# Optimization experiments

Measured on AMD Instinct MI355X. Metric: run time of the kernel, lower is better.

The kernel has to match this reference:

```python
"""One inference step (DEPTH layers) of a hybrid decoder trunk: Griffin-style parallel gated merge of
a causal multi-scale pooling mixer (PoolFormer) and a multi-scale retention mixer (RetNet), each
widened with a SiLU gate path, wrapped in sandwich RMSNorm and adaLN shift/scale/gate conditioning.

Inputs:
  x_prompt  (BATCH, SEQ, D_MODEL)           new sequences, positions 0..SEQ-1
  x_sample  (DEC_BATCH, DEC_SEQ, D_MODEL)   new tokens at positions PAST_LEN..PAST_LEN+DEC_SEQ-1
  state_pool (DEPTH, DEC_BATCH, POOL_BUF, D_POOL)       last 15 pooling-branch input rows
  state_ret  (DEPTH, DEC_BATCH, N_HEADS, HEAD_DK, HEAD_DV) retention recurrent state
  c_prompt (BATCH, D_MODEL), c_sample (DEC_BATCH, D_MODEL)  conditioning vectors
  weights (leading DEPTH axis)
Returns tuple:
  (y_prompt (BATCH, SEQ, D_MODEL),
   y_sample (DEC_BATCH, DEC_SEQ, D_MODEL),
   new_state_pool_prompt (DEPTH, BATCH, POOL_BUF, D_POOL),
   new_state_ret_prompt  (DEPTH, BATCH, N_HEADS, HEAD_DK, HEAD_DV),
   new_state_pool_sample (DEPTH, DEC_BATCH, POOL_BUF, D_POOL),
   new_state_ret_sample  (DEPTH, DEC_BATCH, N_HEADS, HEAD_DK, HEAD_DV))
"""
import jax, jax.numpy as jnp
from jax import lax

D_MODEL = 2048
BATCH = 4
SEQ = 2048
DEPTH = 1
DEC_BATCH = 128
DEC_SEQ = 1
PAST_LEN = 16384

D_POOL = D_MODEL // 2
POOL_WINDOWS = (2, 4, 8, 16)
POOL_GROUPS = len(POOL_WINDOWS)
POOL_GROUP_DIM = D_POOL // POOL_GROUPS
POOL_BUF = max(POOL_WINDOWS) - 1
N_HEADS = 8
HEAD_DK = D_MODEL // 16
HEAD_DV = D_MODEL // 8
D_QK = N_HEADS * HEAD_DK
D_V = N_HEADS * HEAD_DV
CHUNK = 128
ROPE_BASE = 10000.0
EPS = 1e-6
D_IN = 2 * D_POOL + 2 * D_QK + 2 * D_V
SPLITS = (D_POOL, 2 * D_POOL, 2 * D_POOL + D_QK, 2 * D_POOL + 2 * D_QK, 2 * D_POOL + 2 * D_QK + D_V)


def rmsnorm(x, g):
    xf = x.astype(jnp.float32)
    xf = xf * lax.rsqrt(jnp.mean(xf * xf, axis=-1, keepdims=True) + EPS)
    return xf * g.astype(jnp.float32)


def rotary(x, start):
    T = x.shape[1]
    half = HEAD_DK // 2
    inv = ROPE_BASE ** (-jnp.arange(half, dtype=jnp.float32) / half)
    pos = start + jnp.arange(T, dtype=jnp.float32)
    ang = pos[:, None] * inv[None, :]
    cos = jnp.cos(ang)[None, :, None, :]
    sin = jnp.sin(ang)[None, :, None, :]
    x1, x2 = x[..., :half], x[..., half:]
    return jnp.concatenate([x1 * cos - x2 * sin, x1 * sin + x2 * cos], axis=-1)


def pool_mixer(xa, buf, start, pool_w, pool_scale):
    B, T, _ = xa.shape
    P = POOL_BUF
    ext = jnp.concatenate([buf.astype(jnp.float32), xa.astype(jnp.float32)], axis=1)
    cs = jnp.concatenate([jnp.zeros((B, 1, D_POOL), jnp.float32), jnp.cumsum(ext, axis=1)], axis=1)
    pos = start + jnp.arange(T)
    outs = []
    for g, w in enumerate(POOL_WINDOWS):
        sl = slice(g * POOL_GROUP_DIM, (g + 1) * POOL_GROUP_DIM)
        win = cs[:, P + 1:P + 1 + T, sl] - cs[:, P + 1 - w:P + 1 - w + T, sl]
        cnt = jnp.minimum(pos + 1, w).astype(jnp.float32)[None, :, None]
        outs.append(win / cnt - ext[:, P:, sl])
    pooled = jnp.stack(outs, axis=2)
    mixed = jnp.einsum('btgc,gcd->btgd', pooled, pool_w).reshape(B, T, D_POOL) * pool_scale
    return mixed, ext[:, -POOL_BUF:]


def retention(q, k, v, S0):
    B, H, T, _ = q.shape
    C = min(CHUNK, T)
    NC = T // C
    lg = jnp.log1p(-jnp.power(2.0, -5.0 - jnp.arange(N_HEADS, dtype=jnp.float32)))
    idx = jnp.arange(C, dtype=jnp.float32)
    diff = idx[:, None] - idx[None, :]
    dmask = jnp.where(diff[None] >= 0, jnp.exp(jnp.maximum(diff, 0.0)[None] * lg[:, None, None]), 0.0)
    q_dec = jnp.exp((idx + 1.0)[None, :] * lg[:, None])[..., None]
    k_dec = jnp.exp((C - 1.0 - idx)[None, :] * lg[:, None])[..., None]
    chunk_dec = jnp.exp(C * lg)[:, None, None]

    def to_chunks(a):
        return jnp.moveaxis(a.reshape(B, H, NC, C, a.shape[-1]), 2, 0)

    def step(S, inp):
        qc, kc, vc = inp
        scores = jnp.einsum('bhld,bhmd->bhlm', qc, kc) * dmask
        o = jnp.einsum('bhlm,bhmv->bhlv', scores, vc) + jnp.einsum('bhld,bhdv->bhlv', qc * q_dec, S)
        S = chunk_dec * S + jnp.einsum('bhld,bhlv->bhdv', kc * k_dec, vc)
        return S, o

    S, o = lax.scan(step, S0, (to_chunks(q), to_chunks(k), to_chunks(v)))
    o = jnp.moveaxis(o, 0, 2).reshape(B, H, T, HEAD_DV)
    return o, S


def mixer_layer(x, c, buf, S0, start, ada_w, ada_b, g_pre, g_post, w_in, pool_w, pool_scale,
                gn_g, w_a_proj, w_b_proj, w_merge, b_merge, w_out):
    B, T, _ = x.shape
    mod = jax.nn.silu(c.astype(jnp.float32)) @ ada_w + ada_b
    shift, scale, gate = jnp.split(mod, 3, axis=-1)
    h = rmsnorm(x, g_pre) * (1.0 + scale[:, None]) + shift[:, None]
    z = h @ w_in
    a_x, a_g, q, k, v, b_g = jnp.split(z, SPLITS, axis=-1)
    y_a, new_buf = pool_mixer(a_x, buf, start, pool_w, pool_scale)
    y_a = y_a * jax.nn.silu(a_g)
    q = rotary(q.reshape(B, T, N_HEADS, HEAD_DK), start)
    k = rotary(k.reshape(B, T, N_HEADS, HEAD_DK), start) * (HEAD_DK ** -0.5)
    v = v.reshape(B, T, N_HEADS, HEAD_DV)
    o, S = retention(q.transpose(0, 2, 1, 3), k.transpose(0, 2, 1, 3), v.transpose(0, 2, 1, 3),
                     S0.astype(jnp.float32))
    o = o.transpose(0, 2, 1, 3)
    mu = jnp.mean(o, axis=-1, keepdims=True)
    var = jnp.mean(jnp.square(o - mu), axis=-1, keepdims=True)
    o = (o - mu) * lax.rsqrt(var + EPS) * gn_g
    y_b = o.reshape(B, T, D_V) * jax.nn.silu(b_g)
    ya = y_a @ w_a_proj
    yb = y_b @ w_b_proj
    gates = jax.nn.sigmoid(h @ w_merge + b_merge)
    g_a, g_b = jnp.split(gates, 2, axis=-1)
    out = rmsnorm((g_a * ya + g_b * yb) @ w_out, g_post)
    y = x.astype(jnp.float32) + gate[:, None] * out
    return y.astype(x.dtype), new_buf.astype(buf.dtype), S.astype(S0.dtype)


def setup_inputs(seed: int = 0) -> dict:
    key = jax.random.key(seed)
    ks = jax.random.split(key, 20)
    f32 = jnp.float32
    nrm = lambda k, shape, s: jax.random.normal(k, shape, f32) * s
    D = D_MODEL
    return {
        'x_prompt': nrm(ks[0], (BATCH, SEQ, D), 1.0),
        'x_sample': nrm(ks[1], (DEC_BATCH, DEC_SEQ, D), 1.0),
        'state_pool': nrm(ks[2], (DEPTH, DEC_BATCH, POOL_BUF, D_POOL), 1.0),
        'state_ret': nrm(ks[3], (DEPTH, DEC_BATCH, N_HEADS, HEAD_DK, HEAD_DV), 0.5),
        'c_prompt': nrm(ks[4], (BATCH, D), 1.0),
        'c_sample': nrm(ks[5], (DEC_BATCH, D), 1.0),
        'ada_w': nrm(ks[6], (DEPTH, D, 3 * D), 0.5 * D ** -0.5),
        'ada_b': nrm(ks[7], (DEPTH, 3 * D), 0.02),
        'g_pre': 1.0 + nrm(ks[8], (DEPTH, D), 0.02),
        'g_post': 1.0 + nrm(ks[9], (DEPTH, D), 0.02),
        'w_in': nrm(ks[10], (DEPTH, D, D_IN), D ** -0.5),
        'pool_w': nrm(ks[11], (DEPTH, POOL_GROUPS, POOL_GROUP_DIM, POOL_GROUP_DIM), POOL_GROUP_DIM ** -0.5),
        'pool_scale': 1.0 + nrm(ks[12], (DEPTH, D_POOL), 0.02),
        'gn_g': 1.0 + nrm(ks[13], (DEPTH, N_HEADS, HEAD_DV), 0.02),
        'w_a_proj': nrm(ks[14], (DEPTH, D_POOL, D), D_POOL ** -0.5),
        'w_b_proj': nrm(ks[15], (DEPTH, D_V, D), D_V ** -0.5),
        'w_merge': nrm(ks[16], (DEPTH, D, 2 * D), D ** -0.5),
        'b_merge': nrm(ks[17], (DEPTH, 2 * D), 0.02),
        'w_out': nrm(ks[18], (DEPTH, D, D), D ** -0.5),
    }


def reference(x_prompt, x_sample, state_pool, state_ret, c_prompt, c_sample, ada_w, ada_b, g_pre, g_post,
              w_in, pool_w, pool_scale, gn_g, w_a_proj, w_b_proj, w_merge, b_merge, w_out):
    xp, xs = x_prompt, x_sample
    pool_p, ret_p, pool_s, ret_s = [], [], [], []
    for l in range(DEPTH):
        params = (ada_w[l], ada_b[l], g_pre[l], g_post[l], w_in[l], pool_w[l], pool_scale[l], gn_g[l],
                  w_a_proj[l], w_b_proj[l], w_merge[l], b_merge[l], w_out[l])
        buf0 = jnp.zeros((xp.shape[0], POOL_BUF, D_POOL), state_pool.dtype)
        S00 = jnp.zeros((xp.shape[0], N_HEADS, HEAD_DK, HEAD_DV), state_ret.dtype)
        xp, bp, sp = mixer_layer(xp, c_prompt, buf0, S00, 0, *params)
        xs, bs, ss = mixer_layer(xs, c_sample, state_pool[l], state_ret[l], PAST_LEN, *params)
        pool_p.append(bp)
        ret_p.append(sp)
        pool_s.append(bs)
        ret_s.append(ss)
    new_pool_prompt = jnp.stack(pool_p, axis=0)
    new_ret_prompt = jnp.stack(ret_p, axis=0)
    new_pool_sample = jnp.stack(pool_s, axis=0)
    new_ret_sample = jnp.stack(ret_s, axis=0)
    return (xp, xs, new_pool_prompt, new_ret_prompt, new_pool_sample, new_ret_sample)
```

## Files before the change

kernel.hip:

```cpp
#include <hip/hip_runtime.h>
#include <cstdio>
#include <cstdint>

#ifndef PH_MASK
#define PH_MASK 255
#endif
#ifndef REP_PHASE
#define REP_PHASE -1
#define REP_N 1
#endif
#ifndef MK_N_LAUNCHES
#define MK_N_LAUNCHES 1
#endif

namespace pg8 {
#define PG8_LAS __attribute__((address_space(3)))
typedef unsigned short bf16_t;
typedef short bf16x8 __attribute__((ext_vector_type(8)));
typedef float f32x4 __attribute__((ext_vector_type(4)));
typedef unsigned u32x4 __attribute__((ext_vector_type(4)));
typedef unsigned u32x2 __attribute__((ext_vector_type(2)));
constexpr int BM = 256, BK = 64, HALF = 128, HTB = HALF * BK * 2  , STAGE_BYTES = 8 * HTB, NXCD = 8, WGM = 8;

__host__ __device__ __forceinline__ int lds_byte(int r, int c) { const int st = (r >> 4) * 2 + (c >> 5), rr = r & 15, cc = c & 31, ob = rr * 64 + cc * 2; return st * 1024 + (ob ^ (((ob >> 9) & 1) << 5)); }
__host__ __device__ __forceinline__ void stage_rc(int b, int& R, int& C) { const int st = b / 1024, sb = b % 1024, swz = sb ^ (((sb >> 9) & 1) << 5); R = (st >> 1) * 16 + swz / 64; C = (st & 1) * 32 + (swz % 64) / 2; }
__host__ __device__ __forceinline__ int perm32(int rho) { const int n = rho >> 4, i = rho & 15; return 8 * (i >> 2) + 4 * n + (i & 3); }

struct Unit { int pm, pn; };
struct Gemm { const bf16_t* A; const bf16_t* Bt; int K, lda, ldb, a_pn_bytes; };

struct StaticOrder {
    int nM, nN, nwg, G, c;
    __host__ __device__ void init(int M, int N, int G_, int c_) { nM = M / BM; nN = N / BM; nwg = nM * nN; G = G_; c = c_; }
    __host__ __device__ bool next(int i, Unit& u) const {
        const long L = (long)i * G + c; if (L >= nwg) return false;
        int wgid = (int)L; { const int q = nwg / NXCD, r = nwg % NXCD, xcd = wgid % NXCD, off = wgid / NXCD; wgid = (xcd < r ? xcd * (q + 1) : r * (q + 1) + (xcd - r) * q) + off; }
        const int nig = WGM * nN, gid = wgid / nig, fm = gid * WGM, gsz = (nM - fm) < WGM ? (nM - fm) : WGM;
        u.pm = fm + ((wgid % nig) % gsz); u.pn = (wgid % nig) / gsz; return true;
    }
};

__device__ __forceinline__ unsigned cvt_pk_bf16(float lo, float hi) { unsigned r; asm volatile("v_cvt_pk_bf16_f32 %0, %1, %2" : "=v"(r) : "v"(lo), "v"(hi)); return r; }
__device__ __forceinline__ float bf_lo(unsigned w) { return __uint_as_float(w << 16); }
__device__ __forceinline__ float bf_hi(unsigned w) { return __uint_as_float(w & 0xffff0000u); }
__device__ __forceinline__ float sigmoidf_(float v) { return __builtin_amdgcn_rcpf(1.0f + __builtin_amdgcn_exp2f(-1.4426950408889634f * v)); }


template <class Epi, class Sched, bool ALIGN_EPI = false, bool SP2 = false>
__device__ __forceinline__ void gemm_phase(PG8_LAS unsigned char* lds, const Gemm g, const Sched& S, const Epi& E, const int tid) {
    const int wid = __builtin_amdgcn_readfirstlane(tid >> 6), lane = tid & 63, wr = wid >> 2, wc = wid & 3, fr = lane & 15, fq = lane >> 4;
    const int K = g.K, nt = K / BK;
    unsigned voffA[2], voffB[2];
#pragma unroll
    for (int i = 0; i < 2; ++i) { int R, C; stage_rc(tid * 16 + i * 8192, R, C); const int Rb = Epi::PERM ? ((R & ~31) + perm32(R & 31)) : R;
        voffA[i] = (unsigned)(R * g.lda + C) * 2u; voffB[i] = (unsigned)(Rb * g.ldb + C) * 2u; }
    const size_t kstep = (size_t)(BK * 2);
    const size_t hstepA = (size_t)HALF * g.lda * 2, hstepB = (size_t)HALF * g.ldb * 2;
    const size_t tstepA = 2 * hstepA, tstepB = 2 * hstepB;
    const unsigned ldsw = (unsigned)wid * 1024u;
    const int aoff = lds_byte(wr * 64 + fr, fq * 8), boff = lds_byte(wc * 32 + fr, fq * 8);
#define PG8_SA(b, h) (((b) * 2 + (h)) * HTB)
#define PG8_SB(b, h) ((4 + (b) * 2 + (h)) * HTB)
#define PG8_STAGE(bufoff, gbase, voff) do { _Pragma("unroll") for (int _i = 0; _i < 2; ++_i) \
        __builtin_amdgcn_global_load_lds((const unsigned*)((const char*)(gbase) + (voff)[_i]), (PG8_LAS unsigned*)(lds + (bufoff) + ldsw + _i * 8192), 16, 0, 0); } while (0)
#define PG8_LDA(dst, b, h) do { _Pragma("unroll") for (int m = 0; m < 4; ++m) _Pragma("unroll") for (int k = 0; k < 2; ++k) dst[m][k] = *(const PG8_LAS bf16x8*)(lds + PG8_SA(b, h) + aoff + m * 2048 + k * 1024); } while (0)
#define PG8_LDB(dst, b, h) do { _Pragma("unroll") for (int n = 0; n < 2; ++n) _Pragma("unroll") for (int k = 0; k < 2; ++k) dst[n][k] = *(const PG8_LAS bf16x8*)(lds + PG8_SB(b, h) + boff + n * 2048 + k * 1024); } while (0)
#define PG8_MMA(ai, bj, At, Bt) do { __builtin_amdgcn_s_setprio(1); _Pragma("unroll") for (int m = 0; m < 4; ++m) _Pragma("unroll") for (int n = 0; n < 2; ++n) _Pragma("unroll") for (int k = 0; k < 2; ++k) \
        acc[ai][bj][m][n] = __builtin_amdgcn_mfma_f32_16x16x32_bf16(Bt[n][k], At[m][k], acc[ai][bj][m][n], 0, 0, 0); __builtin_amdgcn_s_setprio(0); } while (0)
#define PG8_WAIT_V(n) asm volatile("s_waitcnt vmcnt(" #n ")" ::: "memory")
#define PG8_WAIT_L(n) asm volatile("s_waitcnt lgkmcnt(" #n ")" ::: "memory")
#define PG8_BAR __builtin_amdgcn_s_barrier()
#define PG8_SCHED __builtin_amdgcn_sched_barrier(0)
    Unit cur, nxt; int ui = 0;
    if (!S.next(0, cur)) return;
    f32x4 acc[2][2][4][2];
#pragma unroll
    for (int a = 0; a < 2; ++a)
#pragma unroll
        for (int b = 0; b < 2; ++b)
#pragma unroll
            for (int m = 0; m < 4; ++m)
#pragma unroll
                for (int n = 0; n < 2; ++n) acc[a][b][m][n] = (f32x4){0.f, 0.f, 0.f, 0.f};
    bf16x8 At[4][2], B0[2][2], B1[2][2];
    const char* cA = (const char*)g.A + (size_t)cur.pm * tstepA + (size_t)cur.pn * g.a_pn_bytes; const char* cB = (const char*)g.Bt + (size_t)cur.pn * tstepB;
    if constexpr (SP2) {
        PG8_STAGE(PG8_SB(0, 0), cB, voffB); PG8_STAGE(PG8_SB(0, 1), cB + hstepB, voffB); PG8_STAGE(PG8_SA(0, 0), cA, voffA); PG8_STAGE(PG8_SA(0, 1), cA + hstepA, voffA);
        if (wr == 1) PG8_BAR;
        PG8_WAIT_V(2); PG8_BAR;
        PG8_STAGE(PG8_SB(1, 0), cB + kstep, voffB); PG8_STAGE(PG8_SA(1, 0), cA + kstep, voffA); PG8_STAGE(PG8_SB(1, 1), cB + hstepB + kstep, voffB);
        PG8_WAIT_V(6); PG8_BAR;
    } else {
        PG8_STAGE(PG8_SB(0, 0), cB, voffB); PG8_STAGE(PG8_SA(0, 0), cA, voffA); PG8_STAGE(PG8_SB(0, 1), cB + hstepB, voffB); PG8_STAGE(PG8_SA(0, 1), cA + hstepA, voffA);
        if (wr == 1) PG8_BAR;
        PG8_WAIT_V(4); PG8_BAR;
        PG8_STAGE(PG8_SB(1, 0), cB + kstep, voffB); PG8_STAGE(PG8_SA(1, 0), cA + kstep, voffA); PG8_STAGE(PG8_SB(1, 1), cB + hstepB + kstep, voffB);
        PG8_WAIT_V(6); PG8_BAR;
    }
    for (;;) {
        const bool has_next = S.next(ui + 1, nxt);
        const char* nA = has_next ? (const char*)g.A + (size_t)nxt.pm * tstepA + (size_t)nxt.pn * g.a_pn_bytes : cA; const char* nB = has_next ? (const char*)g.Bt + (size_t)nxt.pn * tstepB : cB;
        for (int t = 0; t < nt; t += 2) {
            if constexpr (Epi::MID_T > 0) { if (t == Epi::MID_T) {
#pragma unroll
                for (int ai = 0; ai < 2; ++ai)
#pragma unroll
                    for (int bj = 0; bj < 2; ++bj) E.template mid<4>(acc[ai][bj], cur.pm * BM + ai * HALF + wr * 64 + fr, cur.pn * BM + bj * HALF + wc * 32, fq); } }
            const bool last = (t == nt - 2);
            const char* a1 = cA + (size_t)(t + 1) * kstep;
            const char* a2 = last ? nA : cA + (size_t)(t + 2) * kstep; const char* b2 = last ? nB : cB + (size_t)(t + 2) * kstep;
            const char* a3 = a2 + kstep; const char* b3 = b2 + kstep;
            if constexpr (SP2) {
            PG8_LDB(B0, 0, 0); PG8_LDB(B1, 0, 1); PG8_SCHED; PG8_LDA(At, 0, 0); PG8_STAGE(PG8_SA(1, 1), a1 + hstepA, voffA);
            PG8_WAIT_V(8); PG8_WAIT_L(0); PG8_BAR; PG8_MMA(0, 0, At, B0); PG8_MMA(0, 1, At, B1); PG8_BAR; PG8_SCHED;
            PG8_LDA(At, 0, 1); PG8_STAGE(PG8_SB(0, 0), b2, voffB); PG8_STAGE(PG8_SB(0, 1), b2 + hstepB, voffB); PG8_STAGE(PG8_SA(0, 0), a2, voffA);
            PG8_WAIT_V(8); PG8_WAIT_L(0); PG8_BAR; PG8_MMA(1, 0, At, B0); PG8_MMA(1, 1, At, B1); PG8_BAR; PG8_SCHED;
            PG8_LDB(B0, 1, 0); PG8_LDB(B1, 1, 1); PG8_SCHED; PG8_LDA(At, 1, 0); PG8_STAGE(PG8_SA(0, 1), a2 + hstepA, voffA);
            PG8_WAIT_V(8); PG8_WAIT_L(0); PG8_BAR; PG8_MMA(0, 0, At, B0); PG8_MMA(0, 1, At, B1); PG8_BAR; PG8_SCHED;
            PG8_LDA(At, 1, 1); PG8_STAGE(PG8_SB(1, 0), b3, voffB); PG8_STAGE(PG8_SB(1, 1), b3 + hstepB, voffB); PG8_STAGE(PG8_SA(1, 0), a3, voffA);
            PG8_WAIT_V(8); PG8_WAIT_L(0); PG8_BAR; PG8_MMA(1, 0, At, B0); PG8_MMA(1, 1, At, B1); PG8_BAR; PG8_SCHED;
            } else {
            PG8_LDB(B0, 0, 0); PG8_SCHED; PG8_LDA(At, 0, 0); PG8_STAGE(PG8_SA(1, 1), a1 + hstepA, voffA);
            PG8_WAIT_L(8); PG8_BAR; PG8_WAIT_L(0); PG8_MMA(0, 0, At, B0); PG8_BAR; PG8_SCHED;
            PG8_LDB(B1, 0, 1); PG8_STAGE(PG8_SB(0, 0), b2, voffB);
            PG8_BAR; PG8_WAIT_L(0); PG8_MMA(0, 1, At, B1); PG8_BAR;
            PG8_LDA(At, 0, 1); PG8_STAGE(PG8_SA(0, 0), a2, voffA);
            PG8_BAR; PG8_WAIT_L(0); PG8_MMA(1, 0, At, B0); PG8_BAR; PG8_SCHED;
            PG8_STAGE(PG8_SB(0, 1), b2 + hstepB, voffB);
            PG8_WAIT_V(6); PG8_BAR; PG8_MMA(1, 1, At, B1); PG8_BAR;
            PG8_LDB(B0, 1, 0); PG8_SCHED; PG8_LDA(At, 1, 0); PG8_STAGE(PG8_SA(0, 1), a2 + hstepA, voffA);
            PG8_WAIT_L(8); PG8_BAR; PG8_WAIT_L(0); PG8_MMA(0, 0, At, B0); PG8_BAR; PG8_SCHED;
            PG8_LDB(B1, 1, 1); PG8_STAGE(PG8_SB(1, 0), b3, voffB);
            PG8_BAR; PG8_WAIT_L(0); PG8_MMA(0, 1, At, B1); PG8_BAR;
            PG8_LDA(At, 1, 1); PG8_STAGE(PG8_SA(1, 0), a3, voffA);
            PG8_BAR; PG8_WAIT_L(0); PG8_MMA(1, 0, At, B0); PG8_BAR; PG8_SCHED;
            PG8_STAGE(PG8_SB(1, 1), b3 + hstepB, voffB);
            PG8_WAIT_V(6); PG8_BAR; PG8_MMA(1, 1, At, B1); PG8_BAR;
            }
        }
        if constexpr (ALIGN_EPI) { if (wr == 0) PG8_BAR; }
#pragma unroll
        for (int ai = 0; ai < 2; ++ai)
#pragma unroll
            for (int bj = 0; bj < 2; ++bj) E.template core<4>(acc[ai][bj], cur.pm * BM + ai * HALF + wr * 64 + fr, cur.pn * BM + bj * HALF + wc * 32, fq);
        if (!has_next) break;
#pragma unroll
        for (int a = 0; a < 2; ++a)
#pragma unroll
            for (int b = 0; b < 2; ++b)
#pragma unroll
                for (int m = 0; m < 4; ++m)
#pragma unroll
                    for (int n = 0; n < 2; ++n) acc[a][b][m][n] = (f32x4){0.f, 0.f, 0.f, 0.f};
        cur = nxt; cA = nA; cB = nB; ++ui;
        if constexpr (ALIGN_EPI) { if (wr == 1) PG8_BAR; }
    }
    PG8_WAIT_V(0);
    if constexpr (!ALIGN_EPI) { if (wr == 0) PG8_BAR; }
    PG8_BAR;
#undef PG8_SA
#undef PG8_SB
#undef PG8_STAGE
#undef PG8_LDA
#undef PG8_LDB
#undef PG8_MMA
#undef PG8_WAIT_V
#undef PG8_WAIT_L
#undef PG8_BAR
#undef PG8_SCHED
}

template <class Epi>
__device__ __forceinline__ void sgemm_phase(PG8_LAS unsigned char* lds, const Gemm g, const int row_base, const int n_units, const int first, const int stride, const Epi& E, const int tid) {
    const int wid = __builtin_amdgcn_readfirstlane(tid >> 6), lane = tid & 63, wr = wid >> 1, wc = wid & 1, fr = lane & 15, fq = lane >> 4;
    const int nt = g.K / BK;
    unsigned voffA[2], voffB;
#pragma unroll
    for (int i = 0; i < 2; ++i) { int R, C; stage_rc(tid * 16 + i * 8192, R, C); voffA[i] = (unsigned)(R * g.lda + C) * 2u;
        if (i == 0) { const int Rb = Epi::PERM ? ((R & ~31) + perm32(R & 31)) : R; voffB = (unsigned)(Rb * g.ldb + C) * 2u; } }
    const unsigned ldsw = (unsigned)wid * 1024u;
    const int aoff = lds_byte(wr * 32 + fr, fq * 8), boff = 16384 + lds_byte(wc * 32 + fr, fq * 8);
    constexpr int SLOT = 24576;
#define SG_STAGE(slot, pa, pb) do { \
        __builtin_amdgcn_global_load_lds((const unsigned*)((pa) + voffA[0]), (PG8_LAS unsigned*)(lds + (slot) * SLOT + ldsw), 16, 0, 0); \
        __builtin_amdgcn_global_load_lds((const unsigned*)((pa) + voffA[1]), (PG8_LAS unsigned*)(lds + (slot) * SLOT + ldsw + 8192), 16, 0, 0); \
        __builtin_amdgcn_global_load_lds((const unsigned*)((pb) + voffB), (PG8_LAS unsigned*)(lds + (slot) * SLOT + 16384 + ldsw), 16, 0, 0); } while (0)
    const char* cA = (const char*)g.A;
    for (int ui = first; ui < n_units; ui += stride) {
        const char* cB = (const char*)g.Bt + (size_t)ui * 64 * g.ldb * 2;
        f32x4 acc[2][2];
#pragma unroll
        for (int m = 0; m < 2; ++m)
#pragma unroll
            for (int n = 0; n < 2; ++n) acc[m][n] = (f32x4){0.f, 0.f, 0.f, 0.f};
        SG_STAGE(0, cA, cB); SG_STAGE(1, cA + 128, cB + 128); SG_STAGE(2, cA + 256, cB + 256);
        for (int t = 0; t < nt; ++t) {
            if constexpr (Epi::MID_T > 0) { if (t == Epi::MID_T) E.template mid<2>(acc, row_base + wr * 32 + fr, ui * 64 + wc * 32, fq); }
            asm volatile("s_waitcnt vmcnt(6)" ::: "memory"); __builtin_amdgcn_s_barrier();
            { const int tn = (t + 3 < nt) ? t + 3 : nt - 1; const int sl = (t + 3) & 3; SG_STAGE(sl, cA + (size_t)tn * 128, cB + (size_t)tn * 128); }
            const PG8_LAS unsigned char* sp = lds + (t & 3) * SLOT;
            bf16x8 At[2][2], Bt[2][2];
#pragma unroll
            for (int m = 0; m < 2; ++m)
#pragma unroll
                for (int k = 0; k < 2; ++k) At[m][k] = *(const PG8_LAS bf16x8*)(sp + aoff + m * 2048 + k * 1024);
#pragma unroll
            for (int n = 0; n < 2; ++n)
#pragma unroll
                for (int k = 0; k < 2; ++k) Bt[n][k] = *(const PG8_LAS bf16x8*)(sp + boff + n * 2048 + k * 1024);
            asm volatile("s_waitcnt lgkmcnt(0)" ::: "memory");
            __builtin_amdgcn_sched_barrier(0);
#pragma unroll
            for (int m = 0; m < 2; ++m)
#pragma unroll
                for (int n = 0; n < 2; ++n)
#pragma unroll
                    for (int k = 0; k < 2; ++k) acc[m][n] = __builtin_amdgcn_mfma_f32_16x16x32_bf16(Bt[n][k], At[m][k], acc[m][n], 0, 0, 0);
        }
        asm volatile("s_waitcnt vmcnt(0)" ::: "memory"); __builtin_amdgcn_s_barrier();
        E.template core<2>(acc, row_base + wr * 32 + fr, ui * 64 + wc * 32, fq);
    }
#undef SG_STAGE
}
}

constexpr int NWAVES = 8;
constexpr int DM = 2048, MP = 8192, MS = 128, SEQ = 2048, MT = 8448;
constexpr int DPOOL = 1024, NH = 8, DK = 128, DV = 256, DIN = 8192, LDZ = 12288, LDY = 3072;
constexpr int ZC_AX = 0, ZC_AG = 1024, ZC_Q = 2048, ZC_K = 3072, ZC_V = 4096, ZC_BG = 6144, ZC_GA = 8192, ZC_GB = 10240;
constexpr float EPS = 1e-6f;
constexpr int PAST = 16384;
constexpr size_t O_YP = 0, O_YS = 16777216, O_PP = 17039360, O_RP = 17100800, O_PS = 18149376, O_RS = 20115456;

constexpr size_t MiB = 1u << 20;
constexpr size_t WS_CTL = 0, CTL_ZERO_BYTES = 1 * MiB;
constexpr size_t WS_ROPE = 1 * MiB;
constexpr size_t WS_MOD = 3 * MiB;
constexpr size_t WS_SS = 7 * MiB;
constexpr size_t WS_WCAT = 16 * MiB;
constexpr size_t WS_WAB = 64 * MiB;
constexpr size_t WS_WOUT = 76 * MiB;
constexpr size_t WS_POOLW = 84 * MiB;
constexpr size_t WS_H = 96 * MiB;
constexpr size_t WS_Z = 130 * MiB;
constexpr size_t WS_YAB = 328 * MiB;
constexpr size_t WS_POOLED = 378 * MiB;
constexpr size_t WS_SN = 396 * MiB;
constexpr size_t WS_MB = 428 * MiB;
constexpr size_t WS_END = 462 * MiB;
constexpr int CW_BAR = 4096;

constexpr int RING_OFF = 0, RING_BYTES = 131072;
constexpr int LDSCTL_OFF = RING_BYTES, MISC_OFF = LDSCTL_OFF + 320;
constexpr int STAT_OFF = RING_BYTES + 1024;
constexpr int LDS_BYTES = 147456;

#define GAS __attribute__((address_space(1)))
#define LAS __attribute__((address_space(3)))
typedef unsigned short bf16;
typedef unsigned v4u __attribute__((ext_vector_type(4)));
typedef unsigned v2u __attribute__((ext_vector_type(2)));
typedef float f32x4 __attribute__((ext_vector_type(4)));
typedef float f32x16 __attribute__((ext_vector_type(16)));
typedef short bf16x8 __attribute__((ext_vector_type(8)));
typedef short s16x4 __attribute__((ext_vector_type(4)));
typedef GAS unsigned gu32;
#define RLX_AGENT __ATOMIC_RELAXED, __HIP_MEMORY_SCOPE_AGENT
#define LDS_WAIT() asm volatile("s_waitcnt lgkmcnt(0)" ::: "memory")
#define VM_WAIT() asm volatile("s_waitcnt vmcnt(0)" ::: "memory")
__device__ __forceinline__ unsigned f2bf(float f) { unsigned u = __builtin_bit_cast(unsigned, f); return (u + 0x7fffu + ((u >> 16) & 1u)) >> 16; }
__device__ __forceinline__ unsigned pk2(float lo, float hi) { return f2bf(lo) | (f2bf(hi) << 16); }
__device__ __forceinline__ float bflo(unsigned w) { return __uint_as_float(w << 16); }
__device__ __forceinline__ float bfhi(unsigned w) { return __uint_as_float(w & 0xffff0000u); }
__device__ __forceinline__ float bf1(bf16 b) { return __uint_as_float((unsigned)b << 16); }
__device__ __forceinline__ float silu_(float v) { return v * __builtin_amdgcn_rcpf(1.0f + __builtin_amdgcn_exp2f(-1.4426950408889634f * v)); }
__device__ __forceinline__ float wave_sum(float v) {
#pragma unroll
    for (int o = 1; o < 64; o <<= 1) v += __shfl_xor(v, o);
    return v;
}
__device__ __forceinline__ float lg2gamma(int h) {
    const float t[8] = {-0.04580368961312479f, -0.02272007650008353f, -0.011315313227834146f, -0.005646563141142063f, -0.0028205190623786626f, -0.0014095702546713536f, -0.0007046129765893727f, -0.0003522634716290214f};
    float r = t[0];
#pragma unroll
    for (int i = 1; i < 8; ++i) r = (h == i) ? t[i] : r;
    return r;
}

__device__ __forceinline__ int fresh_lane() { unsigned m_ = ~0u; asm volatile("" : "+s"(m_)); return (int)__builtin_amdgcn_mbcnt_hi(m_, __builtin_amdgcn_mbcnt_lo(m_, 0u)); }
#define XB_TMO      128
#define XB_XCNT(j)  (256  + 64 * (j))
#define XB_XSUB(j)  (1280 + 64 * (j))
#define XB_XGEN(j)  (2304 + 64 * (j))
#define XB_TOP      3328
#define XB_TOPGEN   3392
#define XCD_BAR_WORDS 3456
#define XB_SPIN_CAP (1u << 18)
__device__ __forceinline__ unsigned xb_ld(unsigned* p)              { return __hip_atomic_load(p, __ATOMIC_RELAXED, __HIP_MEMORY_SCOPE_AGENT); }
__device__ __forceinline__ unsigned xb_add(unsigned* p, unsigned v) { return __hip_atomic_fetch_add(p, v, __ATOMIC_RELAXED, __HIP_MEMORY_SCOPE_AGENT); }
__device__ __forceinline__ unsigned xb_xcc_id() { return (unsigned)__builtin_amdgcn_s_getreg((3 << 11) | 20) & 0xFu; }
#define XB_SPIN(cond, bar) do { unsigned _sp = 0; while (cond) { __builtin_amdgcn_s_sleep(1); \
    if ((++_sp & 255u) == 0u) { if (xb_ld(&(bar)[XB_TMO])) break; if (_sp > XB_SPIN_CAP) { atomicAdd(&(bar)[XB_TMO], 1u); break; } } } } while (0)
struct XcdBarrier { unsigned* bar; unsigned x; volatile LAS unsigned* st; int wave; };
__device__ __forceinline__ XcdBarrier xcd_barrier_post(unsigned* bar, volatile LAS unsigned* st, int wave) {
    XcdBarrier b; b.bar = bar; b.x = xb_xcc_id(); b.st = st; b.wave = wave;
    if (wave == 0 && fresh_lane() == 0) (void)xb_add(&bar[XB_XCNT(b.x)], 1u);
    return b;
}
__device__ __forceinline__ void xcd_barrier_complete(unsigned* bar, unsigned x, unsigned& nloc, unsigned& nx) {
    const unsigned G = gridDim.x * gridDim.y * gridDim.z;
    unsigned sum, cnt, mine, sp = 0u;
    for (;;) {
        sum = 0u; cnt = 0u; mine = 0u;
#pragma unroll
        for (unsigned j = 0; j < 16; ++j) { const unsigned c = xb_ld(&bar[XB_XCNT(j)]); sum += c; cnt += (c > 0u) ? 1u : 0u; mine = (j == x) ? c : mine; }
        if (sum == G) break;
        __builtin_amdgcn_s_sleep(1);
        if ((++sp & 255u) == 0u) { if (xb_ld(&bar[XB_TMO])) break; if (sp > XB_SPIN_CAP) { atomicAdd(&bar[XB_TMO], 1u); break; } }
    }
    nloc = mine > 0u ? mine : 1u; nx = cnt > 0u ? cnt : 1u;
}
__device__ __forceinline__ void xcd_barrier(const XcdBarrier& b) {
    asm volatile("s_waitcnt vmcnt(0)" ::: "memory");
    __syncthreads();
    if (b.wave == 0 && fresh_lane() == 0) {
        unsigned* bar = b.bar;
        __builtin_amdgcn_s_waitcnt(0);
        unsigned nloc = b.st[0], nx = b.st[1];
        if (nloc == 0u) { xcd_barrier_complete(bar, b.x, nloc, nx); b.st[0] = nloc; b.st[1] = nx; }
        const unsigned old = xb_add(&bar[XB_XSUB(b.x)], 1u);
        const unsigned gen = old / nloc;
        if (old + 1u == (gen + 1u) * nloc) {
            __builtin_amdgcn_fence(__ATOMIC_RELEASE, "agent");
            asm volatile("s_waitcnt vmcnt(0)" ::: "memory");
            const unsigned og = xb_add(&bar[XB_TOP], 1u);
            const unsigned tg = og / nx;
            if (og + 1u == (tg + 1u) * nx) xb_add(&bar[XB_TOPGEN], 1u);
            else XB_SPIN(xb_ld(&bar[XB_TOPGEN]) == tg, bar);
            __builtin_amdgcn_fence(__ATOMIC_ACQUIRE, "agent");
            xb_add(&bar[XB_XGEN(b.x)], 1u);
            asm volatile("s_waitcnt vmcnt(0)" ::: "memory");
        } else {
            XB_SPIN(xb_ld(&bar[XB_XGEN(b.x)]) == gen, bar);
            __builtin_amdgcn_fence(__ATOMIC_ACQUIRE, "agent");
            asm volatile("s_waitcnt vmcnt(0)" ::: "memory");
        }
    }
    __syncthreads();
}

struct Frame {
    LAS unsigned char* lds;
    volatile LAS unsigned* MISC;
    gu32* ctl;
    int tid, lane, wave;
    int vcu, G;
    const float *x_p, *x_s, *st_pool, *st_ret, *c_p, *c_s, *ada_w, *ada_b, *g_pre, *g_post, *w_in, *pool_w, *pool_scale, *gn_g, *w_a, *w_b, *w_merge, *b_merge, *w_out;
    float* out;
    float *ropec, *ropes, *mod, *ss;
    bf16 *Wcat, *Wab, *Wout, *PoolW, *H, *Z, *YAB, *POOLED, *SN, *MB;
};

struct EpiZ {
    static constexpr bool PERM = true; static constexpr int MID_T = 0;
    bf16* Z; const float* bmerge; const float* ropec; const float* ropes; float* out_pp; float* out_ps;
    template <int NM> __device__ __forceinline__ void core(const pg8::f32x4 (&a)[NM][2], int row0, int cs, int fq) const {
        using namespace pg8;
        if (cs >= ZC_Q && cs < ZC_V) {
            const float ksc = (cs >= ZC_K) ? 0.08838834764831845f : 1.0f;
            const int j0 = 16 * ((cs & 127) >> 5) + 4 * fq, hb = cs & ~127;
#pragma unroll
            for (int m = 0; m < NM; ++m) {
                const int row = row0 + m * 16; const int pos = row < MP ? (row & (SEQ - 1)) : SEQ;
                const f32x4 c4 = *(const f32x4*)(ropec + pos * 64 + j0), s4 = *(const f32x4*)(ropes + pos * 64 + j0);
                bf16* rowp = Z + (size_t)row * LDZ + hb + j0;
                const f32x4 v0 = a[m][0], v1 = a[m][1];
                const f32x4 o1 = (v0 * c4 - v1 * s4) * ksc, o2 = (v0 * s4 + v1 * c4) * ksc;
                u32x2 w1, w2; w1.x = cvt_pk_bf16(o1[0], o1[1]); w1.y = cvt_pk_bf16(o1[2], o1[3]); w2.x = cvt_pk_bf16(o2[0], o2[1]); w2.y = cvt_pk_bf16(o2[2], o2[3]);
                *(u32x2*)rowp = w1; *(u32x2*)(rowp + 64) = w2;
            }
            return;
        }
        const int act = (cs >= ZC_GA) ? 2 : (((cs >= ZC_AG && cs < ZC_Q) || (cs >= ZC_BG)) ? 1 : 0);
        const int col = cs + 8 * fq;
        f32x4 bv[2];
#pragma unroll
        for (int n = 0; n < 2; ++n) bv[n] = (act == 2) ? *(const f32x4*)(bmerge + (col - ZC_GA) + 4 * n) : (f32x4){0.f, 0.f, 0.f, 0.f};
#pragma unroll
        for (int m = 0; m < NM; ++m) {
            const int row = row0 + m * 16;
            f32x4 v0 = a[m][0] + bv[0], v1 = a[m][1] + bv[1];
            if (act == 1) {
#pragma unroll
                for (int e = 0; e < 4; ++e) { v0[e] = silu_(v0[e]); v1[e] = silu_(v1[e]); }
            } else if (act == 2) {
#pragma unroll
                for (int e = 0; e < 4; ++e) { v0[e] = sigmoidf_(v0[e]); v1[e] = sigmoidf_(v1[e]); }
            }
            u32x4 w; w.x = cvt_pk_bf16(v0[0], v0[1]); w.y = cvt_pk_bf16(v0[2], v0[3]); w.z = cvt_pk_bf16(v1[0], v1[1]); w.w = cvt_pk_bf16(v1[2], v1[3]);
            *(u32x4*)(Z + (size_t)row * LDZ + col) = w;
            if (cs < ZC_AG) {
                if (row < MP) { const int t = row & (SEQ - 1); if (t >= SEQ - 15) { float* o = out_pp + ((size_t)((row >> 11) * 15 + (t - (SEQ - 15)))) * DPOOL + col; *(f32x4*)o = v0; *(f32x4*)(o + 4) = v1; } }
                else if (row < MP + MS) { float* o = out_ps + ((size_t)((row - MP) * 15 + 14)) * DPOOL + col; *(f32x4*)o = v0; *(f32x4*)(o + 4) = v1; }
            }
        }
    }
    template <int NM> __device__ __forceinline__ void mid(pg8::f32x4 (&)[NM][2], int, int, int) const {}
};
struct EpiPool {
    static constexpr bool PERM = true; static constexpr int MID_T = 0;
    bf16* Y; const bf16* Z; const float* pscale;
    template <int NM> __device__ __forceinline__ void core(const pg8::f32x4 (&a)[NM][2], int row0, int cs, int fq) const {
        using namespace pg8;
        const int col = cs + 8 * fq;
        const f32x4 ps0 = *(const f32x4*)(pscale + col), ps1 = *(const f32x4*)(pscale + col + 4);
#pragma unroll
        for (int m = 0; m < NM; ++m) {
            const int row = row0 + m * 16;
            const u32x4 g = *(const u32x4*)(Z + (size_t)row * LDZ + ZC_AG + col);
            f32x4 v0 = a[m][0] * ps0, v1 = a[m][1] * ps1;
            v0[0] *= bf_lo(g.x); v0[1] *= bf_hi(g.x); v0[2] *= bf_lo(g.y); v0[3] *= bf_hi(g.y);
            v1[0] *= bf_lo(g.z); v1[1] *= bf_hi(g.z); v1[2] *= bf_lo(g.w); v1[3] *= bf_hi(g.w);
            u32x4 w; w.x = cvt_pk_bf16(v0[0], v0[1]); w.y = cvt_pk_bf16(v0[2], v0[3]); w.z = cvt_pk_bf16(v1[0], v1[1]); w.w = cvt_pk_bf16(v1[2], v1[3]);
            *(u32x4*)(Y + (size_t)row * LDY + col) = w;
        }
    }
    template <int NM> __device__ __forceinline__ void mid(pg8::f32x4 (&)[NM][2], int, int, int) const {}
};
struct EpiMerge {
    static constexpr bool PERM = true; static constexpr int MID_T = 16;
    bf16* O; const bf16* Z;
    template <int NM> __device__ __forceinline__ void mid(pg8::f32x4 (&a)[NM][2], int row0, int cs, int fq) const {
        using namespace pg8;
        const bf16* zb = Z + (size_t)row0 * LDZ + ZC_GA + cs + 8 * fq;
        asm volatile("" : "+v"(zb));
#pragma unroll
        for (int m = 0; m < NM; ++m) {
            const bf16* zr = zb + (size_t)(m * 16) * LDZ;
            const u32x4 ga = *(const u32x4*)zr, gb = *(const u32x4*)(zr + (ZC_GB - ZC_GA));
            f32x4& v0 = a[m][0]; f32x4& v1 = a[m][1];
            v0[0] *= bf_lo(ga.x) * __builtin_amdgcn_rcpf(bf_lo(gb.x)); v0[1] *= bf_hi(ga.x) * __builtin_amdgcn_rcpf(bf_hi(gb.x)); v0[2] *= bf_lo(ga.y) * __builtin_amdgcn_rcpf(bf_lo(gb.y)); v0[3] *= bf_hi(ga.y) * __builtin_amdgcn_rcpf(bf_hi(gb.y));
            v1[0] *= bf_lo(ga.z) * __builtin_amdgcn_rcpf(bf_lo(gb.z)); v1[1] *= bf_hi(ga.z) * __builtin_amdgcn_rcpf(bf_hi(gb.z)); v1[2] *= bf_lo(ga.w) * __builtin_amdgcn_rcpf(bf_lo(gb.w)); v1[3] *= bf_hi(ga.w) * __builtin_amdgcn_rcpf(bf_hi(gb.w));
            if (m & 1) asm volatile("" ::: "memory");
        }
    }
    template <int NM> __device__ __forceinline__ void core(const pg8::f32x4 (&a)[NM][2], int row0, int cs, int fq) const {
        using namespace pg8;
        const int col = cs + 8 * fq;
#pragma unroll
        for (int m = 0; m < NM; ++m) {
            const int row = row0 + m * 16;
            const u32x4 g = *(const u32x4*)(Z + (size_t)row * LDZ + ZC_GB + col);
            f32x4 v0 = a[m][0], v1 = a[m][1];
            v0[0] *= bf_lo(g.x); v0[1] *= bf_hi(g.x); v0[2] *= bf_lo(g.y); v0[3] *= bf_hi(g.y);
            v1[0] *= bf_lo(g.z); v1[1] *= bf_hi(g.z); v1[2] *= bf_lo(g.w); v1[3] *= bf_hi(g.w);
            u32x4 w; w.x = cvt_pk_bf16(v0[0], v0[1]); w.y = cvt_pk_bf16(v0[2], v0[3]); w.z = cvt_pk_bf16(v1[0], v1[1]); w.w = cvt_pk_bf16(v1[2], v1[3]);
            *(u32x4*)(O + (size_t)row * DM + col) = w;
        }
    }
};
struct EpiOut {
    static constexpr bool PERM = false; static constexpr int MID_T = 0;
    float* out; float* ss;
    template <int NM> __device__ __forceinline__ void core(const pg8::f32x4 (&a)[NM][2], int row0, int cs, int fq) const {
        using namespace pg8;
#pragma unroll
        for (int m = 0; m < NM; ++m) {
            const int row = row0 + m * 16;
            float s = 0.f;
#pragma unroll
            for (int n = 0; n < 2; ++n) { const f32x4 v = a[m][n]; s += (v[0] * v[0] + v[1] * v[1]) + (v[2] * v[2] + v[3] * v[3]); }
            s += __shfl_xor(s, 16); s += __shfl_xor(s, 32);
            if (fq == 0) ss[(size_t)row * 64 + (cs >> 5)] = s;
            if (row < MP + MS) {
                float* rowp = out + (row < MP ? O_YP + (size_t)row * DM : O_YS + (size_t)(row - MP) * DM) + cs + 4 * fq;
#pragma unroll
                for (int n = 0; n < 2; ++n) *(f32x4*)(rowp + n * 16) = a[m][n];
            }
        }
    }
    template <int NM> __device__ __forceinline__ void mid(pg8::f32x4 (&)[NM][2], int, int, int) const {}
};

__device__ __forceinline__ int rot_row(int n) { const int L = n & 127, hf = L >> 6, j = L & 63; return (n & ~127) + 32 * (j >> 4) + 8 * ((j >> 2) & 3) + 4 * hf + (j & 3); }
__device__ __forceinline__ void p0_transpose_item(const float* W, int N, bf16* WT, int ldw, int row_off, int koff, int rot_lo, int rot_hi, LAS float* scr, int item, int lane) {
    const int nblk = N / 32, kb = item / nblk, nb = item % nblk, k0 = 64 * kb, n0 = 32 * nb;
#pragma unroll 8
    for (int i = 0; i < 32; ++i) { const int kk = 2 * i + (lane >> 5); scr[kk * 33 + (lane & 31)] = __builtin_nontemporal_load(W + (size_t)(k0 + kk) * N + n0 + (lane & 31)); }
    LDS_WAIT(); asm volatile("" ::: "memory");
    const int c = lane & 7;
#pragma unroll
    for (int j = 0; j < 4; ++j) { const int n = (lane >> 3) + 8 * j; const LAS float* s = scr + (8 * c) * 33 + n;
        v4u o; o.x = pk2(s[0 * 33], s[1 * 33]); o.y = pk2(s[2 * 33], s[3 * 33]); o.z = pk2(s[4 * 33], s[5 * 33]); o.w = pk2(s[6 * 33], s[7 * 33]);
        int nn = n0 + n; if (nn >= rot_lo && nn < rot_hi) nn = rot_row(nn);
        *(GAS v4u*)(WT + (size_t)(row_off + nn) * ldw + koff + k0 + 8 * c) = o; }
    LDS_WAIT(); asm volatile("" ::: "memory");
}
__device__ __forceinline__ void p0_mod_item(Frame& F, int strip) {
    const int n0 = strip * 32, lane = F.lane, fr = lane & 15, fq = lane >> 4, wave = F.wave;
    f32x4 acc[9][2];
#pragma unroll
    for (int a = 0; a < 9; ++a) { acc[a][0] = (f32x4){0.f, 0.f, 0.f, 0.f}; acc[a][1] = (f32x4){0.f, 0.f, 0.f, 0.f}; }
    for (int ks = 0; ks < 8; ++ks) {
        const int k0 = wave * 256 + ks * 32 + 8 * fq;
        bf16x8 bfr[2];
#pragma unroll
        for (int nt = 0; nt < 2; ++nt) {
            float w[8];
#pragma unroll
            for (int j = 0; j < 8; ++j) w[j] = __builtin_nontemporal_load(F.ada_w + (size_t)(k0 + j) * 6144 + n0 + 16 * nt + fr);
            v4u p; p.x = pk2(w[0], w[1]); p.y = pk2(w[2], w[3]); p.z = pk2(w[4], w[5]); p.w = pk2(w[6], w[7]);
            bfr[nt] = __builtin_bit_cast(bf16x8, p);
        }
#pragma unroll
        for (int mt = 0; mt < 9; ++mt) {
            const int row = 16 * mt + fr;
            f32x4 a0 = (f32x4){0.f, 0.f, 0.f, 0.f}, a1 = a0;
            if (row < 132) { const float* cp = (row < 4 ? F.c_p + (size_t)row * DM : F.c_s + (size_t)(row - 4) * DM) + k0; a0 = *(const f32x4*)cp; a1 = *(const f32x4*)(cp + 4); }
            v4u p; p.x = pk2(silu_(a0[0]), silu_(a0[1])); p.y = pk2(silu_(a0[2]), silu_(a0[3])); p.z = pk2(silu_(a1[0]), silu_(a1[1])); p.w = pk2(silu_(a1[2]), silu_(a1[3]));
            const bf16x8 afr = __builtin_bit_cast(bf16x8, p);
            acc[mt][0] = __builtin_amdgcn_mfma_f32_16x16x32_bf16(afr, bfr[0], acc[mt][0], 0, 0, 0);
            acc[mt][1] = __builtin_amdgcn_mfma_f32_16x16x32_bf16(afr, bfr[1], acc[mt][1], 0, 0, 0);
        }
    }
    LAS float* red = (LAS float*)F.lds;
    for (int w = 0; w < 8; ++w) {
        if (wave == w) {
#pragma unroll
            for (int mt = 0; mt < 9; ++mt)
#pragma unroll
                for (int nt = 0; nt < 2; ++nt)
#pragma unroll
                    for (int r = 0; r < 4; ++r) { const int idx = (16 * mt + 4 * fq + r) * 32 + 16 * nt + fr; if (w == 0) red[idx] = acc[mt][nt][r]; else red[idx] += acc[mt][nt][r]; }
        }
        __syncthreads();
    }
    for (int i = F.tid; i < 132 * 32; i += NWAVES * 64) { const int r = i >> 5, cc = i & 31; F.mod[(size_t)r * 6144 + n0 + cc] = red[i] + F.ada_b[n0 + cc]; }
    __syncthreads();
}
__device__ __forceinline__ void rope_entry(int prow, int i, float* cosT, float* sinT) {
    double th = 1.0, bs = 0.8659643233600653;
    for (int e = i; e; e >>= 1) { if (e & 1) th *= bs; bs *= bs; }
    const double t2 = th * th; double c = 1.0, s = th, tc = 1.0, ts = th;
#pragma unroll 1
    for (int n = 1; n <= 12; ++n) { tc *= -t2 / (double)((2 * n - 1) * (2 * n)); c += tc; ts *= -t2 / (double)((2 * n) * (2 * n + 1)); s += ts; }
    const int pos = prow < SEQ ? prow : PAST;
    double rc = 1.0, rs = 0.0, bc = c, bn = s;
    for (int e = pos; e; e >>= 1) { if (e & 1) { const double t = rc * bc - rs * bn; rs = rc * bn + rs * bc; rc = t; } const double t = bc * bc - bn * bn; bn = 2.0 * bc * bn; bc = t; }
    cosT[prow * 64 + i] = (float)rc; sinT[prow * 64 + i] = (float)rs;
}
__device__ __forceinline__ void p0_prologue(Frame& F) {
    if (F.vcu < 192) for (int s = F.vcu; s < 192; s += F.G) p0_mod_item(F, s);
    LAS float* scr = (LAS float*)(F.lds + RING_OFF + F.wave * 16384);
    const int gw = F.vcu * NWAVES + F.wave, NGW = F.G * NWAVES;
    constexpr int I_IN = 32 * 256, I_MG = 32 * 128, I_A = 16 * 64, I_B = 32 * 64, I_O = 32 * 64, I_P = 4 * 8;
    constexpr int NITEMS = I_IN + I_MG + I_A + I_B + I_O + 4 * I_P;
    for (int it = gw; it < NITEMS; it += NGW) {
        int r = it;
        if (r < I_IN) { p0_transpose_item(F.w_in, DIN, F.Wcat, DM, 0, 0, ZC_Q, ZC_V, scr, r, F.lane); continue; } r -= I_IN;
        if (r < I_MG) { p0_transpose_item(F.w_merge, 4096, F.Wcat, DM, DIN, 0, 0, 0, scr, r, F.lane); continue; } r -= I_MG;
        if (r < I_A) { p0_transpose_item(F.w_a, DM, F.Wab, LDY, 0, 0, 0, 0, scr, r, F.lane); continue; } r -= I_A;
        if (r < I_B) { p0_transpose_item(F.w_b, DM, F.Wab, LDY, 0, 1024, 0, 0, scr, r, F.lane); continue; } r -= I_B;
        if (r < I_O) { p0_transpose_item(F.w_out, DM, F.Wout, DM, 0, 0, 0, 0, scr, r, F.lane); continue; } r -= I_O;
        { const int g = r / I_P; p0_transpose_item(F.pool_w + (size_t)g * 65536, 256, F.PoolW, 256, g * 256, 0, 0, 0, scr, r % I_P, F.lane); }
    }
    const int gt = F.vcu * (NWAVES * 64) + F.tid, NGT = F.G * NWAVES * 64;
    for (int e = gt; e < 2049 * 64; e += NGT) rope_entry(e >> 6, e & 63, F.ropec, F.ropes);
}

__device__ __forceinline__ void h_row(Frame& F, const float* xrow, const float* modrow, bf16* orow) {
    const GAS f32x4* xr = (const GAS f32x4*)xrow + F.lane;
    f32x4 v[8]; float s = 0.f;
#pragma unroll
    for (int j = 0; j < 8; ++j) { v[j] = xr[64 * j]; s += (v[j].x * v[j].x + v[j].y * v[j].y) + (v[j].z * v[j].z + v[j].w * v[j].w); }
    const float rstd = 1.0f / sqrtf(wave_sum(s) * (1.0f / DM) + EPS);
    GAS v2u* o8 = (GAS v2u*)orow + F.lane;
#pragma unroll
    for (int j = 0; j < 8; ++j) {
        const int col = 4 * F.lane + 256 * j;
        const f32x4 g = *(const f32x4*)(F.g_pre + col), sh = *(const f32x4*)(modrow + col), sc = *(const f32x4*)(modrow + DM + col);
        const f32x4 o = v[j] * rstd * g * (sc + 1.0f) + sh;
        v2u w; w.x = pk2(o.x, o.y); w.y = pk2(o.z, o.w); o8[64 * j] = w;
    }
}

__device__ __forceinline__ unsigned off_a(unsigned row, unsigned ch) { return 2048u * (row >> 3) + 512u * (ch >> 2) + 64u * (row & 7) + 16u * ((ch & 3) ^ ((row >> 2) & 3)); }
struct RowA { unsigned e, d; };
struct TrA { unsigned t0, t1; };
__device__ __forceinline__ RowA row_addr(unsigned lane) { RowA r; r.e = off_a(lane & 31, lane >> 5); r.d = off_a(lane & 31, 2 + (lane >> 5)) - r.e; return r; }
__device__ __forceinline__ TrA tr_addr(unsigned lane) { const unsigned h = lane >> 5, blk = (lane >> 4) & 1, q = (lane & 15) >> 2, p = lane & 3; TrA t;
    t.t0 = off_a(8 * h + q, 2 * blk + (p >> 1)) + 8 * (p & 1); t.t1 = off_a(8 * h + 4 + q, 2 * blk + (p >> 1)) + 8 * (p & 1); return t; }
__device__ __forceinline__ bf16x8 frag_row(const LAS unsigned char* img, const RowA& ra, int s) { return *(const LAS bf16x8*)(img + (ra.e + (unsigned)(s & 1) * ra.d + 512u * (unsigned)(s >> 1))); }
__device__ __forceinline__ bf16x8 frag_tr(const LAS unsigned char* img, const TrA& ta, int c, int ks) {
    const s16x4 lo = __builtin_bit_cast(s16x4, __builtin_amdgcn_ds_read_tr16_b64_v4i16((LAS s16x4*)(img + ta.t0 + 512 * c + 4096 * ks)));
    const s16x4 hi = __builtin_bit_cast(s16x4, __builtin_amdgcn_ds_read_tr16_b64_v4i16((LAS s16x4*)(img + ta.t1 + 512 * c + 4096 * ks)));
    return __builtin_shufflevector(lo, hi, 0, 1, 2, 3, 4, 5, 6, 7);
}
#define MFMA32(a, b, c) __builtin_amdgcn_mfma_f32_32x32x16_bf16((a), (b), (c), 0, 0, 0)
__device__ __forceinline__ int crow(int reg, int h) { return (reg & 3) + 8 * (reg >> 2) + 4 * h; }

__device__ __forceinline__ void ret_ab_unit(Frame& F, int unit) {
    const int bh = unit >> 3, dh = (unit >> 2) & 1, dq = unit & 3, b = bh >> 3, h = bh & 7, lane = fresh_lane(), wave = F.wave, hh = lane >> 5, tid_ = wave * 64 + lane;
    const float lg = lg2gamma(h);
    const float cdec = __builtin_amdgcn_exp2f(128.0f * lg);
    const int di = wave & 1, dj = (wave >> 1) & 1;
    const TrA ta = tr_addr(lane);
    f32x16 acc;
#pragma unroll
    for (int e = 0; e < 16; ++e) acc[e] = 0.f;
    const bf16* Zb = F.Z + (size_t)(b * SEQ) * LDZ;
    v4u r0[4], r1[4];
#define AB_LOAD(c, R) do { _Pragma("unroll") for (int i = 0; i < 2; ++i) { const int n = tid_ + 512 * i, row = n >> 3, ch = n & 7; const bf16* rp = Zb + (size_t)((c) * 128 + row) * LDZ; \
        R[i] = *(const GAS v4u*)(rp + ZC_K + h * DK + dh * 64 + ch * 8); R[2 + i] = *(const GAS v4u*)(rp + ZC_V + h * DV + dq * 64 + ch * 8); } } while (0)
#define AB_STORE(buf, R) do { _Pragma("unroll") for (int i = 0; i < 2; ++i) { const int n = tid_ + 512 * i, row = n >> 3, ch = n & 7; \
        const float d = __builtin_amdgcn_exp2f((float)(127 - row) * lg); v4u kk = R[i]; \
        kk.x = pk2(bflo(kk.x) * d, bfhi(kk.x) * d); kk.y = pk2(bflo(kk.y) * d, bfhi(kk.y) * d); kk.z = pk2(bflo(kk.z) * d, bfhi(kk.z) * d); kk.w = pk2(bflo(kk.w) * d, bfhi(kk.w) * d); \
        const unsigned o = (unsigned)(buf) * 65536u + (unsigned)(row >> 5) * 8192u + off_a(row & 31, ch); \
        *(LAS v4u*)(F.lds + o) = kk; *(LAS v4u*)(F.lds + 32768u + o) = R[2 + i]; } } while (0)
#define AB_STEP(c, RC, RN) do { \
        if ((c) + 2 < 16) AB_LOAD((c) + 2, RC); \
        if (wave < 4) { \
            if ((c) > 0) { v4u w0, w1; w0.x = pk2(acc[0], acc[1]); w0.y = pk2(acc[2], acc[3]); w0.z = pk2(acc[4], acc[5]); w0.w = pk2(acc[6], acc[7]); \
                w1.x = pk2(acc[8], acc[9]); w1.y = pk2(acc[10], acc[11]); w1.z = pk2(acc[12], acc[13]); w1.w = pk2(acc[14], acc[15]); \
                bf16* sn = F.SN + ((((size_t)(bh * 16 + (c)) * 32 + (2 * dh + di) * 8 + (2 * dq + dj)) * 64 + lane) * 16); \
                *(GAS v4u*)sn = w0; *(GAS v4u*)(sn + 8) = w1; } \
            _Pragma("unroll") for (int e = 0; e < 16; ++e) acc[e] *= cdec; \
            const LAS unsigned char* kb = F.lds + ((c) & 1) * 65536; const LAS unsigned char* vb = kb + 32768; \
            _Pragma("unroll") for (int kk = 0; kk < 8; ++kk) acc = MFMA32(frag_tr(kb + (kk >> 1) * 8192, ta, di, kk & 1), frag_tr(vb + (kk >> 1) * 8192, ta, dj, kk & 1), acc); \
        } \
        if ((c) + 1 < 16) AB_STORE(((c) + 1) & 1, RN); \
        __syncthreads(); } while (0)
    AB_LOAD(0, r0); AB_LOAD(1, r1); AB_STORE(0, r0); __syncthreads();
#pragma unroll 1
    for (int c = 0; c < 16; c += 2) { AB_STEP(c, r0, r1); AB_STEP(c + 1, r1, r0); }
#undef AB_LOAD
#undef AB_STORE
#undef AB_STEP
    if (wave < 4) {
        float* so = F.out + O_RP + (size_t)bh * (DK * DV);
        const int dv = 64 * dq + 32 * dj + (lane & 31);
#pragma unroll
        for (int e = 0; e < 16; ++e) so[(size_t)(64 * dh + 32 * di + crow(e, hh)) * DV + dv] = acc[e];
    }
}

__device__ __forceinline__ void pooled_prompt(Frame& F, int it0, int it1) {
    for (int it = it0 + F.tid; it < it1; it += NWAVES * 64) {
        const int row = it >> 7, q = it & 127, t = row & (SEQ - 1), w = 2 << (q >> 5), cnt = (t + 1 < w) ? t + 1 : w;
        const bf16* p = F.Z + (size_t)row * LDZ + ZC_AX + q * 8;
        v4u x[16];
#pragma unroll
        for (int j = 0; j < 16; ++j) x[j] = (j < cnt) ? *(const GAS v4u*)(p - (size_t)j * LDZ) : (v4u){0u, 0u, 0u, 0u};
        float s[8] = {0.f, 0.f, 0.f, 0.f, 0.f, 0.f, 0.f, 0.f};
#pragma unroll
        for (int j = 0; j < 16; ++j) { s[0] += bflo(x[j].x); s[1] += bfhi(x[j].x); s[2] += bflo(x[j].y); s[3] += bfhi(x[j].y); s[4] += bflo(x[j].z); s[5] += bfhi(x[j].z); s[6] += bflo(x[j].w); s[7] += bfhi(x[j].w); }
        const float inv = 1.0f / (float)cnt;
        const float a[8] = {bflo(x[0].x), bfhi(x[0].x), bflo(x[0].y), bfhi(x[0].y), bflo(x[0].z), bfhi(x[0].z), bflo(x[0].w), bfhi(x[0].w)};
        v4u o; o.x = pk2(s[0] * inv - a[0], s[1] * inv - a[1]); o.y = pk2(s[2] * inv - a[2], s[3] * inv - a[3]); o.z = pk2(s[4] * inv - a[4], s[5] * inv - a[5]); o.w = pk2(s[6] * inv - a[6], s[7] * inv - a[7]);
        *(GAS v4u*)(F.POOLED + (size_t)row * DPOOL + q * 8) = o;
    }
}
__device__ __forceinline__ void pooled_sample(Frame& F, int it0, int it1) {
    for (int it = it0 + F.tid; it < it1; it += NWAVES * 64) {
        const int bs = it >> 7, q = it & 127, w = 2 << (q >> 5);
        const v4u x = *(const GAS v4u*)(F.Z + (size_t)(MP + bs) * LDZ + ZC_AX + q * 8);
        float a[8] = {bflo(x.x), bfhi(x.x), bflo(x.y), bfhi(x.y), bflo(x.z), bfhi(x.z), bflo(x.w), bfhi(x.w)}, s[8];
#pragma unroll
        for (int e = 0; e < 8; ++e) s[e] = a[e];
        const float* sp = F.st_pool + (size_t)bs * 15 * DPOOL + q * 8;
        float* op = F.out + O_PS + (size_t)bs * 15 * DPOOL + q * 8;
#pragma unroll
        for (int i = 14; i >= 0; --i) {
            const f32x4 b0 = *(const f32x4*)(sp + (size_t)i * DPOOL), b1 = *(const f32x4*)(sp + (size_t)i * DPOOL + 4);
            if (i >= 1) { *(f32x4*)(op + (size_t)(i - 1) * DPOOL) = b0; *(f32x4*)(op + (size_t)(i - 1) * DPOOL + 4) = b1; }
            if (15 - i < w) { s[0] += b0.x; s[1] += b0.y; s[2] += b0.z; s[3] += b0.w; s[4] += b1.x; s[5] += b1.y; s[6] += b1.z; s[7] += b1.w; }
        }
        const float inv = 1.0f / (float)w;
        v4u o; o.x = pk2(s[0] * inv - a[0], s[1] * inv - a[1]); o.y = pk2(s[2] * inv - a[2], s[3] * inv - a[3]); o.z = pk2(s[4] * inv - a[4], s[5] * inv - a[5]); o.w = pk2(s[6] * inv - a[6], s[7] * inv - a[7]);
        *(GAS v4u*)(F.POOLED + (size_t)(MP + bs) * DPOOL + q * 8) = o;
    }
}
__device__ __forceinline__ void ret_sample_item(Frame& F, int item) {
    const int bs = item >> 3, h = item & 7, lane = F.lane, wave = F.wave, row = MP + bs;
    const float gam = 1.0f - __builtin_amdgcn_exp2f((float)(-5 - h));
    const bf16* zr = F.Z + (size_t)row * LDZ;
    f32x4 v4; { const v2u x = *(const GAS v2u*)(zr + ZC_V + h * DV + 4 * lane); v4 = (f32x4){bflo(x.x), bfhi(x.x), bflo(x.y), bfhi(x.y)}; }
    const float* s0 = F.st_ret + ((size_t)(bs * NH + h) * DK) * DV + 4 * lane;
    float* s1 = F.out + O_RS + ((size_t)(bs * NH + h) * DK) * DV + 4 * lane;
    f32x4 o4 = (f32x4){0.f, 0.f, 0.f, 0.f};
    f32x4 sv[16];
#pragma unroll
    for (int r = 0; r < 16; ++r) sv[r] = __builtin_nontemporal_load((const f32x4*)(s0 + (size_t)(16 * wave + r) * DV));
#pragma unroll
    for (int r = 0; r < 16; ++r) {
        const int dk = 16 * wave + r;
        const float qd = bf1(zr[ZC_Q + h * DK + dk]), kd = bf1(zr[ZC_K + h * DK + dk]);
        const f32x4 sn = sv[r] * gam + v4 * kd;
        __builtin_nontemporal_store(sn, (f32x4*)(s1 + (size_t)dk * DV));
        o4 += sn * qd;
    }
    LAS float* part = (LAS float*)(F.lds);
    *(LAS f32x4*)(part + wave * 256 + 4 * lane) = o4;
    __syncthreads();
    if (wave == 0) {
        f32x4 o = *(LAS f32x4*)(part + 4 * lane);
#pragma unroll
        for (int w = 1; w < 8; ++w) o += *(LAS f32x4*)(part + w * 256 + 4 * lane);
        const float mu = wave_sum((o.x + o.y) + (o.z + o.w)) * (1.0f / DV);
        o = o - mu;
        const float var = wave_sum((o.x * o.x + o.y * o.y) + (o.z * o.z + o.w * o.w)) * (1.0f / DV);
        const float rstd = 1.0f / sqrtf(var + EPS);
        const f32x4 g = *(const f32x4*)(F.gn_g + h * DV + 4 * lane);
        const v2u x = *(const GAS v2u*)(zr + ZC_BG + h * DV + 4 * lane);
        o = o * rstd * g; o.x *= bflo(x.x); o.y *= bfhi(x.x); o.z *= bflo(x.y); o.w *= bfhi(x.y);
        v2u wv; wv.x = pk2(o.x, o.y); wv.y = pk2(o.z, o.w);
        *(GAS v2u*)(F.YAB + (size_t)row * LDY + 1024 + h * DV + 4 * lane) = wv;
    }
    __syncthreads();
}

__device__ __forceinline__ void ret_c_unit(Frame& F, int unit) {
    const int bh = unit >> 4, c = unit & 15, b = bh >> 3, h = bh & 7, lane = fresh_lane(), wave = F.wave, hh = lane >> 5, l31 = lane & 31, tid_ = wave * 64 + lane;
    const float lg = lg2gamma(h);
    const int ti = wave & 3, wh = wave >> 2;
    const RowA ra = row_addr(lane); const TrA ta = tr_addr(lane);
    const int rowbase = b * SEQ + c * 128;
    const bf16* Zb = F.Z + (size_t)rowbase * LDZ;
    LAS unsigned char* Qi = F.lds; LAS unsigned char* Ki = F.lds + 32768; LAS unsigned char* Vi = F.lds + 65536;
    {
        v4u rq[4], rk[4], rv[8];
#pragma unroll
        for (int i = 0; i < 4; ++i) { const int n = tid_ + 512 * i, row = n >> 4, ch = n & 15; const bf16* rp = Zb + (size_t)row * LDZ;
            rq[i] = *(const GAS v4u*)(rp + ZC_Q + h * DK + ch * 8); rk[i] = *(const GAS v4u*)(rp + ZC_K + h * DK + ch * 8); }
#pragma unroll
        for (int i = 0; i < 8; ++i) { const int n = tid_ + 512 * i, row = n >> 5, ch = n & 31; rv[i] = *(const GAS v4u*)(Zb + (size_t)row * LDZ + ZC_V + h * DV + ch * 8); }
#pragma unroll
        for (int i = 0; i < 4; ++i) { const int n = tid_ + 512 * i, row = n >> 4, ch = n & 15; const unsigned o = (unsigned)(row >> 5) * 8192u + off_a(row & 31, ch);
            *(LAS v4u*)(Qi + o) = rq[i]; *(LAS v4u*)(Ki + o) = rk[i]; }
#pragma unroll
        for (int i = 0; i < 8; ++i) { const int n = tid_ + 512 * i, row = n >> 5, ch = n & 31;
            *(LAS v4u*)(Vi + (unsigned)((row >> 5) * 2 + (ch >> 4)) * 8192u + off_a(row & 31, ch & 15)) = rv[i]; }
    }
    const bf16* snb = F.SN + (((size_t)(bh * 16 + c) * 32) * 64 + lane) * 16;
    v4u sf[2][2][4];
    if (c > 0) {
#pragma unroll
        for (int i = 0; i < 2; ++i)
#pragma unroll
            for (int s2 = 0; s2 < 2; ++s2)
#pragma unroll
                for (int j = 0; j < 4; ++j) sf[i][s2][j] = *(const GAS v4u*)(snb + (size_t)(i * 8 + 4 * wh + j) * 1024 + 8 * s2);
    }
    __syncthreads();
    f32x16 X[2];
#pragma unroll
    for (int t = 0; t < 2; ++t) {
        const int sj = 2 * wh + t;
#pragma unroll
        for (int e = 0; e < 16; ++e) X[t][e] = 0.f;
        if (sj <= ti) {
#pragma unroll
            for (int ks = 0; ks < 8; ++ks) X[t] = MFMA32(frag_row(Ki + sj * 8192, ra, ks), frag_row(Qi + ti * 8192, ra, ks), X[t]);
        }
    }
    __syncthreads();
#pragma unroll
    for (int t = 0; t < 2; ++t) {
        const int sj = 2 * wh + t;
        if (sj <= ti) {
            const int tt = 32 * ti + l31;
#pragma unroll
            for (int g = 0; g < 4; ++g) {
                float p[4];
#pragma unroll
                for (int e = 0; e < 4; ++e) { const int s = 32 * sj + 8 * g + 4 * hh + e; const float f = __builtin_amdgcn_exp2f(-(float)(s + 1) * lg); p[e] = (s <= tt) ? X[t][4 * g + e] * f : 0.f; }
                v2u w; w.x = pk2(p[0], p[1]); w.y = pk2(p[2], p[3]);
                *(LAS v2u*)(Ki + ti * 8192 + off_a(l31, 4 * sj + g) + 8 * hh) = w;
            }
        }
    }
    f32x16 O[4];
#pragma unroll
    for (int j = 0; j < 4; ++j)
#pragma unroll
        for (int e = 0; e < 16; ++e) O[j][e] = 0.f;
    const unsigned qb = 2048u * (l31 >> 3) + 64u * (l31 & 7) + 8u * hh, qm = (l31 >> 2) & 3;
    const LAS unsigned char* Qt = Qi + ti * 8192 + qb;
#define QFRAG(i, s2) __builtin_shufflevector(*(const LAS s16x4*)(Qt + 512 * (i) + 16 * ((2 * (s2)) ^ qm)), *(const LAS s16x4*)(Qt + 512 * (i) + 16 * ((2 * (s2) + 1) ^ qm)), 0, 1, 2, 3, 4, 5, 6, 7)
    if (c > 0) {
#pragma unroll
        for (int i = 0; i < 2; ++i)
#pragma unroll
            for (int s2 = 0; s2 < 2; ++s2) { const bf16x8 a = QFRAG(i, s2);
#pragma unroll
                for (int j = 0; j < 4; ++j) O[j] = MFMA32(a, __builtin_bit_cast(bf16x8, sf[i][s2][j]), O[j]); }
#pragma unroll
        for (int i = 0; i < 2; ++i)
#pragma unroll
            for (int s2 = 0; s2 < 2; ++s2)
#pragma unroll
                for (int j = 0; j < 4; ++j) sf[i][s2][j] = *(const GAS v4u*)(snb + (size_t)((i + 2) * 8 + 4 * wh + j) * 1024 + 8 * s2);
    }
    __syncthreads();
    for (int kk = 0; kk < 2 * (ti + 1); ++kk) {
        const bf16x8 a = frag_row(Ki + ti * 8192, ra, kk);
        const LAS unsigned char* vimg = Vi + ((kk >> 1) * 2 + wh) * 8192;
#pragma unroll
        for (int j = 0; j < 4; ++j) O[j] = MFMA32(a, frag_tr(vimg, ta, j, kk & 1), O[j]);
    }
    if (c > 0) {
#pragma unroll
        for (int i = 0; i < 2; ++i)
#pragma unroll
            for (int s2 = 0; s2 < 2; ++s2) { const bf16x8 a = QFRAG(i + 2, s2);
#pragma unroll
                for (int j = 0; j < 4; ++j) O[j] = MFMA32(a, __builtin_bit_cast(bf16x8, sf[i][s2][j]), O[j]); }
    }
#undef QFRAG
    LAS float* st = (LAS float*)(F.lds + STAT_OFF);
    float mu[16], rs[16];
#pragma unroll
    for (int e = 0; e < 16; ++e) {
        const float f = __builtin_amdgcn_exp2f((float)(crow(e, hh) + 32 * ti + 1) * lg);
        float s = 0.f;
#pragma unroll
        for (int j = 0; j < 4; ++j) { O[j][e] *= f; s += O[j][e]; }
        s += __shfl_xor(s, 1); s += __shfl_xor(s, 2); s += __shfl_xor(s, 4); s += __shfl_xor(s, 8); s += __shfl_xor(s, 16);
        if (l31 == 0) st[(32 * ti + crow(e, hh)) * 2 + wh] = s;
    }
    __syncthreads();
#pragma unroll
    for (int e = 0; e < 16; ++e) { const int r = 32 * ti + crow(e, hh); mu[e] = (st[r * 2] + st[r * 2 + 1]) * (1.0f / DV); }
#pragma unroll
    for (int e = 0; e < 16; ++e) {
        float s = 0.f;
#pragma unroll
        for (int j = 0; j < 4; ++j) { O[j][e] -= mu[e]; s += O[j][e] * O[j][e]; }
        s += __shfl_xor(s, 1); s += __shfl_xor(s, 2); s += __shfl_xor(s, 4); s += __shfl_xor(s, 8); s += __shfl_xor(s, 16);
        if (l31 == 0) st[256 + (32 * ti + crow(e, hh)) * 2 + wh] = s;
    }
    __syncthreads();
#pragma unroll
    for (int e = 0; e < 16; ++e) { const int r = 32 * ti + crow(e, hh); rs[e] = 1.0f / sqrtf((st[256 + r * 2] + st[256 + r * 2 + 1]) * (1.0f / DV) + EPS); }
    LAS float* T = (LAS float*)F.lds;
#pragma unroll
    for (int j = 0; j < 4; ++j) {
        const float g = F.gn_g[h * DV + 128 * wh + 32 * j + l31];
#pragma unroll
        for (int e = 0; e < 16; ++e) T[(32 * ti + crow(e, hh)) * 256 + 128 * wh + 32 * j + l31] = O[j][e] * rs[e] * g;
    }
    __syncthreads();
    {
        v4u bg[8];
#pragma unroll
        for (int i = 0; i < 8; ++i) { const int n = tid_ + 512 * i, row = n >> 5, ch = n & 31; bg[i] = *(const GAS v4u*)(Zb + (size_t)row * LDZ + ZC_BG + h * DV + ch * 8); }
#pragma unroll
        for (int i = 0; i < 8; ++i) { const int n = tid_ + 512 * i, row = n >> 5, ch = n & 31;
            const f32x4 t0 = *(const LAS f32x4*)(T + row * 256 + ch * 8), t1 = *(const LAS f32x4*)(T + row * 256 + ch * 8 + 4);
            v4u o; o.x = pk2(t0.x * bflo(bg[i].x), t0.y * bfhi(bg[i].x)); o.y = pk2(t0.z * bflo(bg[i].y), t0.w * bfhi(bg[i].y));
            o.z = pk2(t1.x * bflo(bg[i].z), t1.y * bfhi(bg[i].z)); o.w = pk2(t1.z * bflo(bg[i].w), t1.w * bfhi(bg[i].w));
            *(GAS v4u*)(F.YAB + (size_t)(rowbase + row) * LDY + 1024 + h * DV + ch * 8) = o; }
    }
    __syncthreads();
}


constexpr int CW_Q = 8192;
__device__ __forceinline__ int wg_ticket(Frame& F, int q, int n) {
    __syncthreads();
    if (F.tid == 0) F.MISC[16] = __hip_atomic_fetch_add((unsigned*)(F.ctl + CW_Q + 64 * q), (unsigned)n, __ATOMIC_RELAXED, __HIP_MEMORY_SCOPE_AGENT);
    __syncthreads();
    return (int)F.MISC[16];
}

__device__ __forceinline__ void final_row(Frame& F, const float* xrow, float* yrow, const float* ssrow, const float* gaterow) {
    const float s = ssrow[F.lane];
    const float rstd = 1.0f / sqrtf(wave_sum(s) * (1.0f / DM) + EPS);
#pragma unroll
    for (int j = 0; j < 8; ++j) {
        const int col = 4 * F.lane + 256 * j;
        const f32x4 x = __builtin_nontemporal_load((const f32x4*)(xrow + col)), o = __builtin_nontemporal_load((const f32x4*)(yrow + col)), g = *(const f32x4*)(F.g_post + col), gt = *(const f32x4*)(gaterow + col);
        __builtin_nontemporal_store(x + gt * (o * rstd * g), (f32x4*)(yrow + col));
    }
}

struct Args { const float* in[19]; float* out; unsigned char* ws; int ph_lo, ph_hi; };
constexpr int N_PHASES = 8;
__global__ void __launch_bounds__(NWAVES * 64, 2) hybrid_fwd(Args args) {
    extern __shared__ __attribute__((aligned(16))) unsigned char lds[];
    Frame F;
    F.lds = (LAS unsigned char*)lds;
    F.MISC = (volatile LAS unsigned*)(F.lds + MISC_OFF);
    F.wave = __builtin_amdgcn_readfirstlane((int)threadIdx.x >> 6); F.lane = fresh_lane(); F.tid = F.wave * 64 + F.lane;
    F.G = gridDim.x; { const int bx = blockIdx.x; F.vcu = (F.G % 8 == 0) ? (bx % 8) * (F.G / 8) + bx / 8 : bx; }
    unsigned char* ws = args.ws;
    F.ctl = (gu32*)(ws + WS_CTL);
    F.x_p = args.in[0]; F.x_s = args.in[1]; F.st_pool = args.in[2]; F.st_ret = args.in[3]; F.c_p = args.in[4]; F.c_s = args.in[5]; F.ada_w = args.in[6]; F.ada_b = args.in[7];
    F.g_pre = args.in[8]; F.g_post = args.in[9]; F.w_in = args.in[10]; F.pool_w = args.in[11]; F.pool_scale = args.in[12]; F.gn_g = args.in[13]; F.w_a = args.in[14]; F.w_b = args.in[15];
    F.w_merge = args.in[16]; F.b_merge = args.in[17]; F.w_out = args.in[18]; F.out = args.out;
    F.ropec = (float*)(ws + WS_ROPE); F.ropes = F.ropec + 2049 * 64; F.mod = (float*)(ws + WS_MOD); F.ss = (float*)(ws + WS_SS);
    F.Wcat = (bf16*)(ws + WS_WCAT); F.Wab = (bf16*)(ws + WS_WAB); F.Wout = (bf16*)(ws + WS_WOUT); F.PoolW = (bf16*)(ws + WS_POOLW);
    F.H = (bf16*)(ws + WS_H); F.Z = (bf16*)(ws + WS_Z); F.YAB = (bf16*)(ws + WS_YAB); F.POOLED = (bf16*)(ws + WS_POOLED); F.SN = (bf16*)(ws + WS_SN); F.MB = (bf16*)(ws + WS_MB);
    for (int u = F.tid; u < (LDS_BYTES - LDSCTL_OFF) / 4; u += NWAVES * 64) ((LAS unsigned*)(F.lds + LDSCTL_OFF))[u] = 0u;
    __syncthreads();
    const int lo = args.ph_lo, hi = args.ph_hi;
    XcdBarrier bar; bar.bar = (unsigned*)(F.ctl + CW_BAR); bar.x = 0; bar.st = nullptr; bar.wave = F.wave;
    if (hi - lo > 1) bar = xcd_barrier_post((unsigned*)(F.ctl + CW_BAR), F.MISC + 8, F.wave);
#define IN(k) (lo <= (k) && (k) < hi)
#define PHASE_BEGIN() do { F.lane = fresh_lane(); F.tid = F.wave * 64 + F.lane; } while (0)
#define SEAM(k) do { if (IN(k) && IN((k) + 1)) xcd_barrier(bar); } while (0)
    const int gw = F.vcu * NWAVES + F.wave, NGW = F.G * NWAVES;

    if (((PH_MASK >> 0) & 1) && IN(0)) for (int rep_ = 0; rep_ < (REP_PHASE == 0 ? REP_N : 1); ++rep_) { PHASE_BEGIN(); p0_prologue(F); } SEAM(0);

    if (((PH_MASK >> 1) & 1) && IN(1)) for (int rep_ = 0; rep_ < (REP_PHASE == 1 ? REP_N : 1); ++rep_) { PHASE_BEGIN();
        for (int m = gw; m < MP + MS; m += NGW) {
            const float* xr = m < MP ? F.x_p + (size_t)m * DM : F.x_s + (size_t)(m - MP) * DM;
            const float* mr = F.mod + (size_t)(m < MP ? (m >> 11) : 4 + (m - MP)) * 6144;
            h_row(F, xr, mr, F.H + (size_t)m * DM);
        }
    } SEAM(1);

    if (((PH_MASK >> 2) & 1) && IN(2)) for (int rep_ = 0; rep_ < (REP_PHASE == 2 ? REP_N : 1); ++rep_) { PHASE_BEGIN();
        pg8::Gemm g{F.H, F.Wcat, DM, DM, DM, 0}; pg8::StaticOrder S; S.init(MP, LDZ, F.G, (int)blockIdx.x);
        EpiZ E{F.Z, F.b_merge, F.ropec, F.ropes, F.out + O_PP, F.out + O_PS};
        pg8::gemm_phase<EpiZ, pg8::StaticOrder, true, true>(F.lds + RING_OFF, g, S, E, F.tid);
        PHASE_BEGIN();
        { pg8::Gemm gs{F.H + (size_t)MP * DM, F.Wcat, DM, DM, DM, 0}; pg8::sgemm_phase<EpiZ>(F.lds + RING_OFF, gs, MP, LDZ / 64, F.vcu, F.G, E, F.tid); }
    } SEAM(2);

    if (((PH_MASK >> 3) & 1) && IN(3)) for (int rep_ = 0; rep_ < (REP_PHASE == 3 ? REP_N : 1); ++rep_) { PHASE_BEGIN();
        for (int u = F.vcu; u < 256; u += F.G) ret_ab_unit(F, u);
        PHASE_BEGIN();
        { const int gw512 = F.vcu; for (int k = gw512; k < 2048 + 32; k += F.G) { if (k < 2048) pooled_prompt(F, k * 512, k * 512 + 512); else pooled_sample(F, (k - 2048) * 512, (k - 2048) * 512 + 512); } }
        PHASE_BEGIN();
        for (int it = F.vcu; it < MS * NH; it += F.G) ret_sample_item(F, it);
    } SEAM(3);

    if (((PH_MASK >> 4) & 1) && IN(4)) for (int rep_ = 0; rep_ < (REP_PHASE == 4 ? REP_N : 1); ++rep_) { PHASE_BEGIN();
        { pg8::Gemm g{F.POOLED, F.PoolW, 256, DPOOL, 256, 512}; pg8::StaticOrder S; S.init(MT, DPOOL, F.G, (int)blockIdx.x);
          EpiPool E{F.YAB, F.Z, F.pool_scale};
          pg8::gemm_phase<EpiPool, pg8::StaticOrder, true, true>(F.lds + RING_OFF, g, S, E, F.tid); }
        PHASE_BEGIN();
        for (;;) { const int t = wg_ticket(F, 4 * rep_ + 3, 1); if (t >= 512) break; ret_c_unit(F, t); }
    } SEAM(4);

    if (((PH_MASK >> 5) & 1) && IN(5)) for (int rep_ = 0; rep_ < (REP_PHASE == 5 ? REP_N : 1); ++rep_) { PHASE_BEGIN();
        pg8::Gemm g{F.YAB, F.Wab, LDY, LDY, LDY, 0}; pg8::StaticOrder S; S.init(MP, DM, F.G, (int)blockIdx.x);
        EpiMerge E{F.MB, F.Z};
        pg8::gemm_phase<EpiMerge, pg8::StaticOrder, true, true>(F.lds + RING_OFF, g, S, E, F.tid);
        PHASE_BEGIN();
        { pg8::Gemm gs{F.YAB + (size_t)MP * LDY, F.Wab, LDY, LDY, LDY, 0}; pg8::sgemm_phase<EpiMerge>(F.lds + RING_OFF, gs, MP, DM / 64, F.vcu, F.G, E, F.tid); }
    } SEAM(5);

    if (((PH_MASK >> 6) & 1) && IN(6)) for (int rep_ = 0; rep_ < (REP_PHASE == 6 ? REP_N : 1); ++rep_) { PHASE_BEGIN();
        pg8::Gemm g{F.MB, F.Wout, DM, DM, DM, 0}; pg8::StaticOrder S; S.init(MP, DM, F.G, (int)blockIdx.x);
        EpiOut E{F.out, F.ss};
        pg8::gemm_phase<EpiOut, pg8::StaticOrder, true, true>(F.lds + RING_OFF, g, S, E, F.tid);
        PHASE_BEGIN();
        { pg8::Gemm gs{F.MB + (size_t)MP * DM, F.Wout, DM, DM, DM, 0}; pg8::sgemm_phase<EpiOut>(F.lds + RING_OFF, gs, MP, DM / 64, F.vcu, F.G, E, F.tid); }
    } SEAM(6);

    if (((PH_MASK >> 7) & 1) && IN(7)) for (int rep_ = 0; rep_ < (REP_PHASE == 7 ? REP_N : 1); ++rep_) { PHASE_BEGIN();
        for (int m = gw; m < MP + MS; m += NGW) {
            const float* xr = m < MP ? F.x_p + (size_t)m * DM : F.x_s + (size_t)(m - MP) * DM;
            float* yr = F.out + (m < MP ? O_YP + (size_t)m * DM : O_YS + (size_t)(m - MP) * DM);
            const float* gr = F.mod + (size_t)(m < MP ? (m >> 11) : 4 + (m - MP)) * 6144 + 2 * DM;
            final_row(F, xr, yr, F.ss + (size_t)m * 64, gr);
        }
    }
#undef IN
#undef SEAM
}

extern "C" void kernel_launch(void* const* d_in, const int* in_sizes, int n_in, void* d_out, int out_size, void* d_ws, size_t ws_size, hipStream_t stream) {
    static int grid = 0;
    if (grid == 0) {
        if (n_in != 19 || ws_size < WS_END) { fprintf(stderr, "kernel_launch: unexpected inputs (n_in %d, ws %zu)\n", n_in, ws_size); grid = -1; return; }
        int dev = 0, cus = 0, per_cu = 0;
        if (hipGetDevice(&dev) != hipSuccess || hipDeviceGetAttribute(&cus, hipDeviceAttributeMultiprocessorCount, dev) != hipSuccess) { grid = -1; return; }
        if (hipFuncSetAttribute((const void*)hybrid_fwd, hipFuncAttributeMaxDynamicSharedMemorySize, LDS_BYTES) != hipSuccess) { fprintf(stderr, "kernel_launch: hipFuncSetAttribute failed\n"); grid = -1; return; }
        if (hipOccupancyMaxActiveBlocksPerMultiprocessor(&per_cu, (const void*)hybrid_fwd, NWAVES * 64, LDS_BYTES) != hipSuccess || per_cu < 1) { fprintf(stderr, "kernel_launch: occupancy query says %d\n", per_cu); per_cu = 1; }
        (void)hipGetLastError();
        grid = cus;
    }
    if (grid < 0) return;
    (void)hipMemsetAsync((char*)d_ws + WS_CTL, 0, CTL_ZERO_BYTES, stream);
    Args a{};
    for (int i = 0; i < 19; ++i) a.in[i] = (const float*)d_in[i];
    a.out = (float*)d_out; a.ws = (unsigned char*)d_ws;
    if (MK_N_LAUNCHES == 1) { a.ph_lo = 0; a.ph_hi = N_PHASES; hipLaunchKernelGGL(hybrid_fwd, dim3(grid), dim3(NWAVES * 64), LDS_BYTES, stream, a); }
    else for (int p = 0; p < N_PHASES; ++p) { a.ph_lo = p; a.ph_hi = p + 1; hipLaunchKernelGGL(hybrid_fwd, dim3(grid), dim3(NWAVES * 64), LDS_BYTES, stream, a); }
}
```

Measured before the change: 894.0 us.

## Split fused Z buffer into per-tensor head-major Q/K/V/gate buffers

The GEMM epilogue now writes its projection into separate buffers instead of one wide 12288-column Z matrix. Q, K, V and the retention gate are stored head-major per (batch, head, token), so the retention chunk and sample kernels read contiguous rows instead of large-stride slices. The per-item retention sample loop becomes a contiguous range per workgroup, prefetching the next item's state while computing the current one. Debug repeat hooks are also added for sub-phases. The scattered head-major stores in the epilogue may cost some write coalescing.

```diff
diff --git a/kernel.hip b/kernel.hip
--- a/kernel.hip
+++ b/kernel.hip
@@ -229,6 +229,7 @@
 constexpr int DPOOL = 1024, NH = 8, DK = 128, DV = 256, DIN = 8192, LDZ = 12288, LDY = 3072;
 constexpr int ZC_AX = 0, ZC_AG = 1024, ZC_Q = 2048, ZC_K = 3072, ZC_V = 4096, ZC_BG = 6144, ZC_GA = 8192, ZC_GB = 10240;
 constexpr float EPS = 1e-6f;
+__host__ __device__ __forceinline__ int hm_row(int r, int h) { return r < MP ? (((r >> 11) * NH + h) * SEQ + (r & (SEQ - 1))) : (MP * NH + (r - MP) * NH + h); }
 constexpr int PAST = 16384;
 constexpr size_t O_YP = 0, O_YS = 16777216, O_PP = 17039360, O_RP = 17100800, O_PS = 18149376, O_RS = 20115456;
 
@@ -242,12 +243,13 @@
 constexpr size_t WS_WOUT = 76 * MiB;
 constexpr size_t WS_POOLW = 84 * MiB;
 constexpr size_t WS_H = 96 * MiB;
-constexpr size_t WS_Z = 130 * MiB;
-constexpr size_t WS_YAB = 328 * MiB;
-constexpr size_t WS_POOLED = 378 * MiB;
-constexpr size_t WS_SN = 396 * MiB;
-constexpr size_t WS_MB = 428 * MiB;
-constexpr size_t WS_END = 462 * MiB;
+constexpr size_t WS_AX = 130 * MiB, WS_AG = 147 * MiB, WS_Q = 164 * MiB, WS_K = 181 * MiB, WS_V = 198 * MiB, WS_BG = 231 * MiB, WS_GA = 264 * MiB, WS_GB = 297 * MiB;
+constexpr size_t WS_Z = WS_AX;
+constexpr size_t WS_YAB = 330 * MiB;
+constexpr size_t WS_POOLED = 380 * MiB;
+constexpr size_t WS_SN = 397 * MiB;
+constexpr size_t WS_MB = 430 * MiB;
+constexpr size_t WS_END = 464 * MiB;
 constexpr int CW_BAR = 4096;
 
 constexpr int RING_OFF = 0, RING_BYTES = 131072;
@@ -358,22 +360,22 @@
     const float *x_p, *x_s, *st_pool, *st_ret, *c_p, *c_s, *ada_w, *ada_b, *g_pre, *g_post, *w_in, *pool_w, *pool_scale, *gn_g, *w_a, *w_b, *w_merge, *b_merge, *w_out;
     float* out;
     float *ropec, *ropes, *mod, *ss;
-    bf16 *Wcat, *Wab, *Wout, *PoolW, *H, *Z, *YAB, *POOLED, *SN, *MB;
+    bf16 *Wcat, *Wab, *Wout, *PoolW, *H, *AX, *AG, *Qb, *Kb, *Vb, *BG, *GA, *GB, *YAB, *POOLED, *SN, *MB;
 };
 
 struct EpiZ {
     static constexpr bool PERM = true; static constexpr int MID_T = 0;
-    bf16* Z; const float* bmerge; const float* ropec; const float* ropes; float* out_pp; float* out_ps;
+    bf16 *AX, *AG, *Qb, *Kb, *Vb, *BG, *GA, *GB; const float* bmerge; const float* ropec; const float* ropes; float* out_pp; float* out_ps;
     template <int NM> __device__ __forceinline__ void core(const pg8::f32x4 (&a)[NM][2], int row0, int cs, int fq) const {
         using namespace pg8;
         if (cs >= ZC_Q && cs < ZC_V) {
             const float ksc = (cs >= ZC_K) ? 0.08838834764831845f : 1.0f;
-            const int j0 = 16 * ((cs & 127) >> 5) + 4 * fq, hb = cs & ~127;
+            const int j0 = 16 * ((cs & 127) >> 5) + 4 * fq, hd = (cs >> 7) & 7; bf16* qk = (cs >= ZC_K) ? Kb : Qb;
 #pragma unroll
             for (int m = 0; m < NM; ++m) {
                 const int row = row0 + m * 16; const int pos = row < MP ? (row & (SEQ - 1)) : SEQ;
                 const f32x4 c4 = *(const f32x4*)(ropec + pos * 64 + j0), s4 = *(const f32x4*)(ropes + pos * 64 + j0);
-                bf16* rowp = Z + (size_t)row * LDZ + hb + j0;
+                bf16* rowp = qk + (size_t)hm_row(row, hd) * DK + j0;
                 const f32x4 v0 = a[m][0], v1 = a[m][1];
                 const f32x4 o1 = (v0 * c4 - v1 * s4) * ksc, o2 = (v0 * s4 + v1 * c4) * ksc;
                 u32x2 w1, w2; w1.x = cvt_pk_bf16(o1[0], o1[1]); w1.y = cvt_pk_bf16(o1[2], o1[3]); w2.x = cvt_pk_bf16(o2[0], o2[1]); w2.y = cvt_pk_bf16(o2[2], o2[3]);
@@ -398,7 +400,9 @@
                 for (int e = 0; e < 4; ++e) { v0[e] = sigmoidf_(v0[e]); v1[e] = sigmoidf_(v1[e]); }
             }
             u32x4 w; w.x = cvt_pk_bf16(v0[0], v0[1]); w.y = cvt_pk_bf16(v0[2], v0[3]); w.z = cvt_pk_bf16(v1[0], v1[1]); w.w = cvt_pk_bf16(v1[2], v1[3]);
-            *(u32x4*)(Z + (size_t)row * LDZ + col) = w;
+            bf16* dst = (cs < ZC_AG) ? AX + (size_t)row * DPOOL + col : (cs < ZC_Q) ? AG + (size_t)row * DPOOL + (col - ZC_AG) : (cs < ZC_BG) ? Vb + (size_t)hm_row(row, (cs - ZC_V) >> 8) * DV + (col & 255)
+                      : (cs < ZC_GA) ? BG + (size_t)hm_row(row, (cs - ZC_BG) >> 8) * DV + (col & 255) : (cs < ZC_GB) ? GA + (size_t)row * DM + (col - ZC_GA) : GB + (size_t)row * DM + (col - ZC_GB);
+            *(u32x4*)dst = w;
             if (cs < ZC_AG) {
                 if (row < MP) { const int t = row & (SEQ - 1); if (t >= SEQ - 15) { float* o = out_pp + ((size_t)((row >> 11) * 15 + (t - (SEQ - 15)))) * DPOOL + col; *(f32x4*)o = v0; *(f32x4*)(o + 4) = v1; } }
                 else if (row < MP + MS) { float* o = out_ps + ((size_t)((row - MP) * 15 + 14)) * DPOOL + col; *(f32x4*)o = v0; *(f32x4*)(o + 4) = v1; }
@@ -409,7 +413,7 @@
 };
 struct EpiPool {
     static constexpr bool PERM = true; static constexpr int MID_T = 0;
-    bf16* Y; const bf16* Z; const float* pscale;
+    bf16* Y; const bf16* AG; const float* pscale;
     template <int NM> __device__ __forceinline__ void core(const pg8::f32x4 (&a)[NM][2], int row0, int cs, int fq) const {
         using namespace pg8;
         const int col = cs + 8 * fq;
@@ -417,7 +421,7 @@
 #pragma unroll
         for (int m = 0; m < NM; ++m) {
             const int row = row0 + m * 16;
-            const u32x4 g = *(const u32x4*)(Z + (size_t)row * LDZ + ZC_AG + col);
+            const u32x4 g = *(const u32x4*)(AG + (size_t)row * DPOOL + col);
             f32x4 v0 = a[m][0] * ps0, v1 = a[m][1] * ps1;
             v0[0] *= bf_lo(g.x); v0[1] *= bf_hi(g.x); v0[2] *= bf_lo(g.y); v0[3] *= bf_hi(g.y);
             v1[0] *= bf_lo(g.z); v1[1] *= bf_hi(g.z); v1[2] *= bf_lo(g.w); v1[3] *= bf_hi(g.w);
@@ -429,15 +433,14 @@
 };
 struct EpiMerge {
     static constexpr bool PERM = true; static constexpr int MID_T = 16;
-    bf16* O; const bf16* Z;
+    bf16* O; const bf16* GA; const bf16* GB;
     template <int NM> __device__ __forceinline__ void mid(pg8::f32x4 (&a)[NM][2], int row0, int cs, int fq) const {
         using namespace pg8;
-        const bf16* zb = Z + (size_t)row0 * LDZ + ZC_GA + cs + 8 * fq;
-        asm volatile("" : "+v"(zb));
+        const size_t zoff = (size_t)row0 * DM + cs + 8 * fq; const bf16* za = GA + zoff; const bf16* zb = GB + zoff;
+        asm volatile("" : "+v"(za), "+v"(zb));
 #pragma unroll
         for (int m = 0; m < NM; ++m) {
-            const bf16* zr = zb + (size_t)(m * 16) * LDZ;
-            const u32x4 ga = *(const u32x4*)zr, gb = *(const u32x4*)(zr + (ZC_GB - ZC_GA));
+            const u32x4 ga = *(const u32x4*)(za + (size_t)(m * 16) * DM), gb = *(const u32x4*)(zb + (size_t)(m * 16) * DM);
             f32x4& v0 = a[m][0]; f32x4& v1 = a[m][1];
             v0[0] *= bf_lo(ga.x) * __builtin_amdgcn_rcpf(bf_lo(gb.x)); v0[1] *= bf_hi(ga.x) * __builtin_amdgcn_rcpf(bf_hi(gb.x)); v0[2] *= bf_lo(ga.y) * __builtin_amdgcn_rcpf(bf_lo(gb.y)); v0[3] *= bf_hi(ga.y) * __builtin_amdgcn_rcpf(bf_hi(gb.y));
             v1[0] *= bf_lo(ga.z) * __builtin_amdgcn_rcpf(bf_lo(gb.z)); v1[1] *= bf_hi(ga.z) * __builtin_amdgcn_rcpf(bf_hi(gb.z)); v1[2] *= bf_lo(ga.w) * __builtin_amdgcn_rcpf(bf_lo(gb.w)); v1[3] *= bf_hi(ga.w) * __builtin_amdgcn_rcpf(bf_hi(gb.w));
@@ -450,7 +453,7 @@
 #pragma unroll
         for (int m = 0; m < NM; ++m) {
             const int row = row0 + m * 16;
-            const u32x4 g = *(const u32x4*)(Z + (size_t)row * LDZ + ZC_GB + col);
+            const u32x4 g = *(const u32x4*)(GB + (size_t)row * DM + col);
             f32x4 v0 = a[m][0], v1 = a[m][1];
             v0[0] *= bf_lo(g.x); v0[1] *= bf_hi(g.x); v0[2] *= bf_lo(g.y); v0[3] *= bf_hi(g.y);
             v1[0] *= bf_lo(g.z); v1[1] *= bf_hi(g.z); v1[2] *= bf_lo(g.w); v1[3] *= bf_hi(g.w);
@@ -608,10 +611,10 @@
     f32x16 acc;
 #pragma unroll
     for (int e = 0; e < 16; ++e) acc[e] = 0.f;
-    const bf16* Zb = F.Z + (size_t)(b * SEQ) * LDZ;
+    const bf16* Kh = F.Kb + (size_t)bh * SEQ * DK + dh * 64; const bf16* Vh = F.Vb + (size_t)bh * SEQ * DV + dq * 64;
     v4u r0[4], r1[4];
-#define AB_LOAD(c, R) do { _Pragma("unroll") for (int i = 0; i < 2; ++i) { const int n = tid_ + 512 * i, row = n >> 3, ch = n & 7; const bf16* rp = Zb + (size_t)((c) * 128 + row) * LDZ; \
-        R[i] = *(const GAS v4u*)(rp + ZC_K + h * DK + dh * 64 + ch * 8); R[2 + i] = *(const GAS v4u*)(rp + ZC_V + h * DV + dq * 64 + ch * 8); } } while (0)
+#define AB_LOAD(c, R) do { _Pragma("unroll") for (int i = 0; i < 2; ++i) { const int n = tid_ + 512 * i, row = n >> 3, ch = n & 7; const size_t tr_ = (size_t)((c) * 128 + row); \
+        R[i] = *(const GAS v4u*)(Kh + tr_ * DK + ch * 8); R[2 + i] = *(const GAS v4u*)(Vh + tr_ * DV + ch * 8); } } while (0)
 #define AB_STORE(buf, R) do { _Pragma("unroll") for (int i = 0; i < 2; ++i) { const int n = tid_ + 512 * i, row = n >> 3, ch = n & 7; \
         const float d = __builtin_amdgcn_exp2f((float)(127 - row) * lg); v4u kk = R[i]; \
         kk.x = pk2(bflo(kk.x) * d, bfhi(kk.x) * d); kk.y = pk2(bflo(kk.y) * d, bfhi(kk.y) * d); kk.z = pk2(bflo(kk.z) * d, bfhi(kk.z) * d); kk.w = pk2(bflo(kk.w) * d, bfhi(kk.w) * d); \
@@ -647,10 +650,10 @@
 __device__ __forceinline__ void pooled_prompt(Frame& F, int it0, int it1) {
     for (int it = it0 + F.tid; it < it1; it += NWAVES * 64) {
         const int row = it >> 7, q = it & 127, t = row & (SEQ - 1), w = 2 << (q >> 5), cnt = (t + 1 < w) ? t + 1 : w;
-        const bf16* p = F.Z + (size_t)row * LDZ + ZC_AX + q * 8;
+        const bf16* p = F.AX + (size_t)row * DPOOL + q * 8;
         v4u x[16];
 #pragma unroll
-        for (int j = 0; j < 16; ++j) x[j] = (j < cnt) ? *(const GAS v4u*)(p - (size_t)j * LDZ) : (v4u){0u, 0u, 0u, 0u};
+        for (int j = 0; j < 16; ++j) x[j] = (j < cnt) ? *(const GAS v4u*)(p - (size_t)j * DPOOL) : (v4u){0u, 0u, 0u, 0u};
         float s[8] = {0.f, 0.f, 0.f, 0.f, 0.f, 0.f, 0.f, 0.f};
 #pragma unroll
         for (int j = 0; j < 16; ++j) { s[0] += bflo(x[j].x); s[1] += bfhi(x[j].x); s[2] += bflo(x[j].y); s[3] += bfhi(x[j].y); s[4] += bflo(x[j].z); s[5] += bfhi(x[j].z); s[6] += bflo(x[j].w); s[7] += bfhi(x[j].w); }
@@ -663,7 +666,7 @@
 __device__ __forceinline__ void pooled_sample(Frame& F, int it0, int it1) {
     for (int it = it0 + F.tid; it < it1; it += NWAVES * 64) {
         const int bs = it >> 7, q = it & 127, w = 2 << (q >> 5);
-        const v4u x = *(const GAS v4u*)(F.Z + (size_t)(MP + bs) * LDZ + ZC_AX + q * 8);
+        const v4u x = *(const GAS v4u*)(F.AX + (size_t)(MP + bs) * DPOOL + q * 8);
         float a[8] = {bflo(x.x), bfhi(x.x), bflo(x.y), bfhi(x.y), bflo(x.z), bfhi(x.z), bflo(x.w), bfhi(x.w)}, s[8];
 #pragma unroll
         for (int e = 0; e < 8; ++e) s[e] = a[e];
@@ -680,42 +683,48 @@
         *(GAS v4u*)(F.POOLED + (size_t)(MP + bs) * DPOOL + q * 8) = o;
     }
 }
-__device__ __forceinline__ void ret_sample_item(Frame& F, int item) {
-    const int bs = item >> 3, h = item & 7, lane = F.lane, wave = F.wave, row = MP + bs;
-    const float gam = 1.0f - __builtin_amdgcn_exp2f((float)(-5 - h));
-    const bf16* zr = F.Z + (size_t)row * LDZ;
-    f32x4 v4; { const v2u x = *(const GAS v2u*)(zr + ZC_V + h * DV + 4 * lane); v4 = (f32x4){bflo(x.x), bfhi(x.x), bflo(x.y), bfhi(x.y)}; }
-    const float* s0 = F.st_ret + ((size_t)(bs * NH + h) * DK) * DV + 4 * lane;
-    float* s1 = F.out + O_RS + ((size_t)(bs * NH + h) * DK) * DV + 4 * lane;
-    f32x4 o4 = (f32x4){0.f, 0.f, 0.f, 0.f};
-    f32x4 sv[16];
-#pragma unroll
-    for (int r = 0; r < 16; ++r) sv[r] = __builtin_nontemporal_load((const f32x4*)(s0 + (size_t)(16 * wave + r) * DV));
-#pragma unroll
-    for (int r = 0; r < 16; ++r) {
-        const int dk = 16 * wave + r;
-        const float qd = bf1(zr[ZC_Q + h * DK + dk]), kd = bf1(zr[ZC_K + h * DK + dk]);
-        const f32x4 sn = sv[r] * gam + v4 * kd;
-        __builtin_nontemporal_store(sn, (f32x4*)(s1 + (size_t)dk * DV));
-        o4 += sn * qd;
-    }
-    LAS float* part = (LAS float*)(F.lds);
-    *(LAS f32x4*)(part + wave * 256 + 4 * lane) = o4;
-    __syncthreads();
-    if (wave == 0) {
-        f32x4 o = *(LAS f32x4*)(part + 4 * lane);
-#pragma unroll
-        for (int w = 1; w < 8; ++w) o += *(LAS f32x4*)(part + w * 256 + 4 * lane);
-        const float mu = wave_sum((o.x + o.y) + (o.z + o.w)) * (1.0f / DV);
-        o = o - mu;
-        const float var = wave_sum((o.x * o.x + o.y * o.y) + (o.z * o.z + o.w * o.w)) * (1.0f / DV);
-        const float rstd = 1.0f / sqrtf(var + EPS);
-        const f32x4 g = *(const f32x4*)(F.gn_g + h * DV + 4 * lane);
-        const v2u x = *(const GAS v2u*)(zr + ZC_BG + h * DV + 4 * lane);
-        o = o * rstd * g; o.x *= bflo(x.x); o.y *= bfhi(x.x); o.z *= bflo(x.y); o.w *= bfhi(x.y);
-        v2u wv; wv.x = pk2(o.x, o.y); wv.y = pk2(o.z, o.w);
-        *(GAS v2u*)(F.YAB + (size_t)row * LDY + 1024 + h * DV + 4 * lane) = wv;
-    }
+__device__ __forceinline__ void ret_sample_items(Frame& F, int first, int count) {
+    const int lane = fresh_lane(), wave = F.wave;
+    f32x4 svA[16], svB[16];
+#define RS_LOAD(item, SV) do { const float* s0_ = F.st_ret + ((size_t)(item) * DK + 16 * wave) * DV + 4 * lane; \
+        _Pragma("unroll") for (int r = 0; r < 16; ++r) SV[r] = __builtin_nontemporal_load((const f32x4*)(s0_ + (size_t)r * DV)); } while (0)
+#define RS_BODY(item, SV, buf) do { \
+        const int bs_ = (item) >> 3, h_ = (item) & 7, row_ = MP + bs_; \
+        const float gam_ = 1.0f - __builtin_amdgcn_exp2f((float)(-5 - h_)); \
+        const size_t hr_ = (size_t)(MP * NH) + (size_t)(item); \
+        f32x4 v4_; { const v2u x_ = *(const GAS v2u*)(F.Vb + hr_ * DV + 4 * lane); v4_ = (f32x4){bflo(x_.x), bfhi(x_.x), bflo(x_.y), bfhi(x_.y)}; } \
+        const v4u q0_ = *(const GAS v4u*)(F.Qb + hr_ * DK + 16 * wave), q1_ = *(const GAS v4u*)(F.Qb + hr_ * DK + 16 * wave + 8); \
+        const v4u k0_ = *(const GAS v4u*)(F.Kb + hr_ * DK + 16 * wave), k1_ = *(const GAS v4u*)(F.Kb + hr_ * DK + 16 * wave + 8); \
+        const float qv_[16] = {bflo(q0_.x), bfhi(q0_.x), bflo(q0_.y), bfhi(q0_.y), bflo(q0_.z), bfhi(q0_.z), bflo(q0_.w), bfhi(q0_.w), bflo(q1_.x), bfhi(q1_.x), bflo(q1_.y), bfhi(q1_.y), bflo(q1_.z), bfhi(q1_.z), bflo(q1_.w), bfhi(q1_.w)}; \
+        const float kv_[16] = {bflo(k0_.x), bfhi(k0_.x), bflo(k0_.y), bfhi(k0_.y), bflo(k0_.z), bfhi(k0_.z), bflo(k0_.w), bfhi(k0_.w), bflo(k1_.x), bfhi(k1_.x), bflo(k1_.y), bfhi(k1_.y), bflo(k1_.z), bfhi(k1_.z), bflo(k1_.w), bfhi(k1_.w)}; \
+        float* s1_ = F.out + O_RS + ((size_t)(item) * DK + 16 * wave) * DV + 4 * lane; \
+        f32x4 o4_ = (f32x4){0.f, 0.f, 0.f, 0.f}; \
+        _Pragma("unroll") for (int r = 0; r < 16; ++r) { const f32x4 sn_ = SV[r] * gam_ + v4_ * kv_[r]; __builtin_nontemporal_store(sn_, (f32x4*)(s1_ + (size_t)r * DV)); o4_ += sn_ * qv_[r]; } \
+        LAS float* part_ = (LAS float*)(F.lds) + (buf) * 2048; \
+        *(LAS f32x4*)(part_ + wave * 256 + 4 * lane) = o4_; \
+        __syncthreads(); \
+        if (wave == 0) { \
+            f32x4 o_ = *(LAS f32x4*)(part_ + 4 * lane); \
+            _Pragma("unroll") for (int w = 1; w < 8; ++w) o_ += *(LAS f32x4*)(part_ + w * 256 + 4 * lane); \
+            const float mu_ = wave_sum((o_.x + o_.y) + (o_.z + o_.w)) * (1.0f / DV); \
+            o_ = o_ - mu_; \
+            const float var_ = wave_sum((o_.x * o_.x + o_.y * o_.y) + (o_.z * o_.z + o_.w * o_.w)) * (1.0f / DV); \
+            const float rstd_ = 1.0f / sqrtf(var_ + EPS); \
+            const f32x4 g_ = *(const f32x4*)(F.gn_g + h_ * DV + 4 * lane); \
+            const v2u x_ = *(const GAS v2u*)(F.BG + hr_ * DV + 4 * lane); \
+            o_ = o_ * rstd_ * g_; o_.x *= bflo(x_.x); o_.y *= bfhi(x_.x); o_.z *= bflo(x_.y); o_.w *= bfhi(x_.y); \
+            v2u wv_; wv_.x = pk2(o_.x, o_.y); wv_.y = pk2(o_.z, o_.w); \
+            *(GAS v2u*)(F.YAB + (size_t)row_ * LDY + 1024 + h_ * DV + 4 * lane) = wv_; \
+        } } while (0)
+    RS_LOAD(first, svA);
+#pragma unroll 1
+    for (int k = 0; k < count; k += 2) {
+        if (k + 1 < count) RS_LOAD(first + k + 1, svB);
+        RS_BODY(first + k, svA, 0);
+        if (k + 1 < count) { if (k + 2 < count) RS_LOAD(first + k + 2, svA); RS_BODY(first + k + 1, svB, 1); }
+    }
+#undef RS_LOAD
+#undef RS_BODY
     __syncthreads();
 }
 
@@ -725,15 +734,16 @@
     const int ti = wave & 3, wh = wave >> 2;
     const RowA ra = row_addr(lane); const TrA ta = tr_addr(lane);
     const int rowbase = b * SEQ + c * 128;
-    const bf16* Zb = F.Z + (size_t)rowbase * LDZ;
+    const size_t hrow = (size_t)bh * SEQ + c * 128;
+    const bf16* Qg = F.Qb + hrow * DK; const bf16* Kg = F.Kb + hrow * DK; const bf16* Vg = F.Vb + hrow * DV; const bf16* Bg = F.BG + hrow * DV;
     LAS unsigned char* Qi = F.lds; LAS unsigned char* Ki = F.lds + 32768; LAS unsigned char* Vi = F.lds + 65536;
     {
         v4u rq[4], rk[4], rv[8];
 #pragma unroll
-        for (int i = 0; i < 4; ++i) { const int n = tid_ + 512 * i, row = n >> 4, ch = n & 15; const bf16* rp = Zb + (size_t)row * LDZ;
-            rq[i] = *(const GAS v4u*)(rp + ZC_Q + h * DK + ch * 8); rk[i] = *(const GAS v4u*)(rp + ZC_K + h * DK + ch * 8); }
-#pragma unroll
-        for (int i = 0; i < 8; ++i) { const int n = tid_ + 512 * i, row = n >> 5, ch = n & 31; rv[i] = *(const GAS v4u*)(Zb + (size_t)row * LDZ + ZC_V + h * DV + ch * 8); }
+        for (int i = 0; i < 4; ++i) { const int n = tid_ + 512 * i;
+            rq[i] = *(const GAS v4u*)(Qg + (size_t)n * 8); rk[i] = *(const GAS v4u*)(Kg + (size_t)n * 8); }
+#pragma unroll
+        for (int i = 0; i < 8; ++i) { const int n = tid_ + 512 * i; rv[i] = *(const GAS v4u*)(Vg + (size_t)n * 8); }
 #pragma unroll
         for (int i = 0; i < 4; ++i) { const int n = tid_ + 512 * i, row = n >> 4, ch = n & 15; const unsigned o = (unsigned)(row >> 5) * 8192u + off_a(row & 31, ch);
             *(LAS v4u*)(Qi + o) = rq[i]; *(LAS v4u*)(Ki + o) = rk[i]; }
@@ -853,7 +863,7 @@
     {
         v4u bg[8];
 #pragma unroll
-        for (int i = 0; i < 8; ++i) { const int n = tid_ + 512 * i, row = n >> 5, ch = n & 31; bg[i] = *(const GAS v4u*)(Zb + (size_t)row * LDZ + ZC_BG + h * DV + ch * 8); }
+        for (int i = 0; i < 8; ++i) { const int n = tid_ + 512 * i; bg[i] = *(const GAS v4u*)(Bg + (size_t)n * 8); }
 #pragma unroll
         for (int i = 0; i < 8; ++i) { const int n = tid_ + 512 * i, row = n >> 5, ch = n & 31;
             const f32x4 t0 = *(const LAS f32x4*)(T + row * 256 + ch * 8), t1 = *(const LAS f32x4*)(T + row * 256 + ch * 8 + 4);
@@ -900,7 +910,7 @@
     F.w_merge = args.in[16]; F.b_merge = args.in[17]; F.w_out = args.in[18]; F.out = args.out;
     F.ropec = (float*)(ws + WS_ROPE); F.ropes = F.ropec + 2049 * 64; F.mod = (float*)(ws + WS_MOD); F.ss = (float*)(ws + WS_SS);
     F.Wcat = (bf16*)(ws + WS_WCAT); F.Wab = (bf16*)(ws + WS_WAB); F.Wout = (bf16*)(ws + WS_WOUT); F.PoolW = (bf16*)(ws + WS_POOLW);
-    F.H = (bf16*)(ws + WS_H); F.Z = (bf16*)(ws + WS_Z); F.YAB = (bf16*)(ws + WS_YAB); F.POOLED = (bf16*)(ws + WS_POOLED); F.SN = (bf16*)(ws + WS_SN); F.MB = (bf16*)(ws + WS_MB);
+    F.H = (bf16*)(ws + WS_H); F.AX = (bf16*)(ws + WS_AX); F.AG = (bf16*)(ws + WS_AG); F.Qb = (bf16*)(ws + WS_Q); F.Kb = (bf16*)(ws + WS_K); F.Vb = (bf16*)(ws + WS_V); F.BG = (bf16*)(ws + WS_BG); F.GA = (bf16*)(ws + WS_GA); F.GB = (bf16*)(ws + WS_GB); F.YAB = (bf16*)(ws + WS_YAB); F.POOLED = (bf16*)(ws + WS_POOLED); F.SN = (bf16*)(ws + WS_SN); F.MB = (bf16*)(ws + WS_MB);
     for (int u = F.tid; u < (LDS_BYTES - LDSCTL_OFF) / 4; u += NWAVES * 64) ((LAS unsigned*)(F.lds + LDSCTL_OFF))[u] = 0u;
     __syncthreads();
     const int lo = args.ph_lo, hi = args.ph_hi;
@@ -923,31 +933,31 @@
 
     if (((PH_MASK >> 2) & 1) && IN(2)) for (int rep_ = 0; rep_ < (REP_PHASE == 2 ? REP_N : 1); ++rep_) { PHASE_BEGIN();
         pg8::Gemm g{F.H, F.Wcat, DM, DM, DM, 0}; pg8::StaticOrder S; S.init(MP, LDZ, F.G, (int)blockIdx.x);
-        EpiZ E{F.Z, F.b_merge, F.ropec, F.ropes, F.out + O_PP, F.out + O_PS};
+        EpiZ E{F.AX, F.AG, F.Qb, F.Kb, F.Vb, F.BG, F.GA, F.GB, F.b_merge, F.ropec, F.ropes, F.out + O_PP, F.out + O_PS};
         pg8::gemm_phase<EpiZ, pg8::StaticOrder, true, true>(F.lds + RING_OFF, g, S, E, F.tid);
         PHASE_BEGIN();
         { pg8::Gemm gs{F.H + (size_t)MP * DM, F.Wcat, DM, DM, DM, 0}; pg8::sgemm_phase<EpiZ>(F.lds + RING_OFF, gs, MP, LDZ / 64, F.vcu, F.G, E, F.tid); }
     } SEAM(2);
 
     if (((PH_MASK >> 3) & 1) && IN(3)) for (int rep_ = 0; rep_ < (REP_PHASE == 3 ? REP_N : 1); ++rep_) { PHASE_BEGIN();
-        for (int u = F.vcu; u < 256; u += F.G) ret_ab_unit(F, u);
+        for (int r2 = 0; r2 < (REP_PHASE == 30 ? REP_N : 1); ++r2) for (int u = F.vcu; u < 256; u += F.G) ret_ab_unit(F, u);
         PHASE_BEGIN();
-        { const int gw512 = F.vcu; for (int k = gw512; k < 2048 + 32; k += F.G) { if (k < 2048) pooled_prompt(F, k * 512, k * 512 + 512); else pooled_sample(F, (k - 2048) * 512, (k - 2048) * 512 + 512); } }
+        for (int r2 = 0; r2 < (REP_PHASE == 31 ? REP_N : 1); ++r2) { const int gw512 = F.vcu; for (int k = gw512; k < 2048 + 32; k += F.G) { if (k < 2048) pooled_prompt(F, k * 512, k * 512 + 512); else pooled_sample(F, (k - 2048) * 512, (k - 2048) * 512 + 512); } }
         PHASE_BEGIN();
-        for (int it = F.vcu; it < MS * NH; it += F.G) ret_sample_item(F, it);
+        for (int r2 = 0; r2 < (REP_PHASE == 32 ? REP_N : 1); ++r2) { const int per = (MS * NH + F.G - 1) / F.G; const int f0 = F.vcu * per; if (f0 < MS * NH) ret_sample_items(F, f0, (f0 + per <= MS * NH) ? per : MS * NH - f0); }
     } SEAM(3);
 
     if (((PH_MASK >> 4) & 1) && IN(4)) for (int rep_ = 0; rep_ < (REP_PHASE == 4 ? REP_N : 1); ++rep_) { PHASE_BEGIN();
         { pg8::Gemm g{F.POOLED, F.PoolW, 256, DPOOL, 256, 512}; pg8::StaticOrder S; S.init(MT, DPOOL, F.G, (int)blockIdx.x);
-          EpiPool E{F.YAB, F.Z, F.pool_scale};
+          EpiPool E{F.YAB, F.AG, F.pool_scale};
           pg8::gemm_phase<EpiPool, pg8::StaticOrder, true, true>(F.lds + RING_OFF, g, S, E, F.tid); }
         PHASE_BEGIN();
-        for (;;) { const int t = wg_ticket(F, 4 * rep_ + 3, 1); if (t >= 512) break; ret_c_unit(F, t); }
+        for (int r2 = 0; r2 < (REP_PHASE == 41 ? REP_N : 1); ++r2) for (;;) { const int t = wg_ticket(F, 4 * (rep_ + 2 * r2) + 3, 1); if (t >= 512) break; ret_c_unit(F, t); }
     } SEAM(4);
 
     if (((PH_MASK >> 5) & 1) && IN(5)) for (int rep_ = 0; rep_ < (REP_PHASE == 5 ? REP_N : 1); ++rep_) { PHASE_BEGIN();
         pg8::Gemm g{F.YAB, F.Wab, LDY, LDY, LDY, 0}; pg8::StaticOrder S; S.init(MP, DM, F.G, (int)blockIdx.x);
-        EpiMerge E{F.MB, F.Z};
+        EpiMerge E{F.MB, F.GA, F.GB};
         pg8::gemm_phase<EpiMerge, pg8::StaticOrder, true, true>(F.lds + RING_OFF, g, S, E, F.tid);
         PHASE_BEGIN();
         { pg8::Gemm gs{F.YAB + (size_t)MP * LDY, F.Wab, LDY, LDY, LDY, 0}; pg8::sgemm_phase<EpiMerge>(F.lds + RING_OFF, gs, MP, DM / 64, F.vcu, F.G, E, F.tid); }
```

New measurement: 892.9 us. Within noise of the previous version (-0.1%).
